# Optimization experiments

Measured on AMD Instinct MI355X. Metric: run time of the kernel, lower is better.

## Reference

```python
"""One inference step of a hybrid decoder trunk (DEPTH layers) for two request groups sharing one set of weights.

Layer i (pre-RMSNorm, plain residual adds):
  h = rmsnorm(x); proj = h @ w_in[i]   (single combined input projection, columns split among all branches)
  branch A: Mamba-2 SSD (depthwise causal conv on x/B/C, grouped B/C, chunked exact scan, SiLU gate + grouped RMSNorm)
  branch B: chunked spatial gating unit: u * (tril(W_s) v + b) per 128-position chunk and per head group
  branch C: multi-scale trailing mean pooling (windows 2/4/8/16 per channel group) minus token, per-group linear, channel scale
  merge: x += (sig(ga)*A@Wa + sig(gb)*B@Wb + sig(gc)*C@Wc) @ w_out[i]
  x += SwiGLU(rmsnorm(x));  x += (p[i] @ w_ple_up[i]) * sigmoid(rmsnorm(x) @ w_ple_gate[i])
Final RMSNorm.

Inputs: x_prompt (BATCH, SEQ, D_MODEL), x_sample (DEC_BATCH, DEC_SEQ, D_MODEL),
  state_conv (DEPTH, DEC_BATCH, SSD_CONV-1, SSD_CONV_DIM)   last pre-conv x/B/C rows,
  state_ssm  (DEPTH, DEC_BATCH, SSD_HEADS, SSD_HEAD_DIM, SSD_STATE)  SSD recurrent state,
  state_pool (DEPTH, DEC_BATCH, POOL_BUF, POOL_WIDTH)  last 15 pooling-branch input rows,
  p_prompt (DEPTH, BATCH, SEQ, PLE_DIM), p_sample (DEPTH, DEC_BATCH, DEC_SEQ, PLE_DIM), then weights.
Output tuple:
  (y_prompt (BATCH, SEQ, D_MODEL), y_sample (DEC_BATCH, DEC_SEQ, D_MODEL),
   conv_prompt (DEPTH, BATCH, SSD_CONV-1, SSD_CONV_DIM), ssm_prompt (DEPTH, BATCH, SSD_HEADS, SSD_HEAD_DIM, SSD_STATE),
   pool_prompt (DEPTH, BATCH, POOL_BUF, POOL_WIDTH), sgu_v_prompt (DEPTH, BATCH, SGU_CHUNK, SGU_WIDTH)  v rows of the last chunk,
   conv_sample (DEPTH, DEC_BATCH, SSD_CONV-1, SSD_CONV_DIM), ssm_sample (DEPTH, DEC_BATCH, SSD_HEADS, SSD_HEAD_DIM, SSD_STATE),
   pool_sample (DEPTH, DEC_BATCH, POOL_BUF, POOL_WIDTH), sgu_v_sample (DEPTH, DEC_BATCH, DEC_SEQ, SGU_WIDTH)  v rows of the open chunk)
"""
import math
import jax, jax.numpy as jnp
from jax import lax

D_MODEL = 1024
BATCH = 8
SEQ = 2048
DEPTH = 4
DEC_BATCH = 128
DEC_SEQ = 8
PAST_LEN = 16384

SSD_HEAD_DIM = 64
SSD_HEADS = D_MODEL // SSD_HEAD_DIM
SSD_INNER = SSD_HEADS * SSD_HEAD_DIM
SSD_GROUPS = 2
SSD_STATE = 128
SSD_CONV = 4
SSD_CHUNK = 128
SSD_CONV_DIM = SSD_INNER + 2 * SSD_GROUPS * SSD_STATE
DT_MIN = 0.001
DT_MAX = 0.1
SGU_WIDTH = D_MODEL // 2
SGU_GROUPS = 4
SGU_CHUNK = 128
SGU_GW = SGU_WIDTH // SGU_GROUPS
POOL_WIDTH = D_MODEL // 2
POOL_WINDOWS = (2, 4, 8, 16)
POOL_GROUPS = len(POOL_WINDOWS)
POOL_GW = POOL_WIDTH // POOL_GROUPS
POOL_BUF = max(POOL_WINDOWS) - 1
D_FF = -(-8 * D_MODEL // (3 * 256)) * 256
PLE_DIM = 256
N_BRANCH = 3
EPS = 1e-6
O_Z = 0
O_XBC = O_Z + SSD_INNER
O_DT = O_XBC + SSD_CONV_DIM
O_UV = O_DT + SSD_HEADS
O_POOL = O_UV + 2 * SGU_WIDTH
O_GATE = O_POOL + POOL_WIDTH
IN_DIM = O_GATE + N_BRANCH * D_MODEL


def rmsnorm(x, g):
    xf = x.astype(jnp.float32)
    y = xf * lax.rsqrt(jnp.mean(xf * xf, axis=-1, keepdims=True) + EPS)
    return (y * g.astype(jnp.float32)).astype(x.dtype)


def segsum(a):
    cs = jnp.cumsum(a, axis=-1)
    diff = cs[..., :, None] - cs[..., None, :]
    T = a.shape[-1]
    mask = jnp.tril(jnp.ones((T, T), dtype=bool))
    return jnp.where(mask, diff, -jnp.inf)


def ssd_scan(xdt, da, b, c, h0):
    n, L, H, P = xdt.shape
    G, N = b.shape[2], b.shape[3]
    R = H // G
    Q = min(SSD_CHUNK, L)
    Lp = -(-L // Q) * Q
    pad = Lp - L
    if pad:
        pw = ((0, 0), (0, pad), (0, 0), (0, 0))
        xdt = jnp.pad(xdt, pw)
        b = jnp.pad(b, pw)
        c = jnp.pad(c, pw)
        da = jnp.pad(da, ((0, 0), (0, pad), (0, 0)))
    nc = Lp // Q
    X = xdt.reshape(n, nc, Q, G, R, P)
    A = da.reshape(n, nc, Q, G, R).transpose(0, 3, 4, 1, 2)
    Bc = b.reshape(n, nc, Q, G, N)
    Cc = c.reshape(n, nc, Q, G, N)
    A_cs = jnp.cumsum(A, axis=-1)
    Lmat = jnp.exp(segsum(A))
    CB = jnp.einsum('bclgn,bcsgn->bgcls', Cc, Bc)
    y_diag = jnp.einsum('bgrcls,bcsgrp->bclgrp', CB[:, :, None] * Lmat, X)
    decay_states = jnp.exp(A_cs[..., -1:] - A_cs)
    states = jnp.einsum('bclgn,bgrcl,bclgrp->bcgrpn', Bc, decay_states, X)
    states = jnp.concatenate([h0.reshape(n, 1, G, R, P, N), states], axis=1)
    chunk_tot = jnp.pad(A_cs[..., -1], ((0, 0), (0, 0), (0, 0), (1, 0)))
    decay_chunk = jnp.exp(segsum(chunk_tot))
    new_states = jnp.einsum('bgrzc,bcgrpn->bzgrpn', decay_chunk, states)
    prev_states, final = new_states[:, :-1], new_states[:, -1]
    y_off = jnp.einsum('bclgn,bcgrpn,bgrcl->bclgrp', Cc, prev_states, jnp.exp(A_cs))
    y = (y_diag + y_off).reshape(n, Lp, H, P)[:, :L]
    return y, final.reshape(n, H, P, N)


def ssd_branch(z, xbc, dt_raw, conv_buf, h0, conv_w, conv_b, dt_bias, a_log, d_skip, norm_g):
    n, L, _ = xbc.shape
    dtype = xbc.dtype
    f32 = jnp.float32
    xp = jnp.concatenate([conv_buf.astype(dtype), xbc], axis=1)
    new_conv = xp[:, -(SSD_CONV - 1):]
    acc = xp[:, 0:L] * conv_w[0]
    for k in range(1, SSD_CONV):
        acc = acc + xp[:, k:k + L] * conv_w[k]
    xbc_c = jax.nn.silu((acc + conv_b).astype(f32))
    xs = xbc_c[..., :SSD_INNER].reshape(n, L, SSD_HEADS, SSD_HEAD_DIM)
    bs = xbc_c[..., SSD_INNER:SSD_INNER + SSD_GROUPS * SSD_STATE].reshape(n, L, SSD_GROUPS, SSD_STATE)
    cs = xbc_c[..., SSD_INNER + SSD_GROUPS * SSD_STATE:].reshape(n, L, SSD_GROUPS, SSD_STATE)
    dt = jax.nn.softplus(dt_raw.astype(f32) + dt_bias.astype(f32))
    a = -jnp.exp(a_log.astype(f32))
    y, h_last = ssd_scan(xs * dt[..., None], dt * a, bs, cs, h0.astype(f32))
    y = y + d_skip.astype(f32)[:, None] * xs
    y = y.reshape(n, L, SSD_INNER) * jax.nn.silu(z.astype(f32))
    yg = y.reshape(n, L, SSD_GROUPS, SSD_INNER // SSD_GROUPS)
    yg = yg * lax.rsqrt(jnp.mean(yg * yg, axis=-1, keepdims=True) + EPS)
    y = yg.reshape(n, L, SSD_INNER) * norm_g.astype(f32)
    return y.astype(dtype), new_conv, h_last.astype(h0.dtype)


def sgu_branch(uv, ln_g, ln_b, w_sp, b_sp):
    n, L, _ = uv.shape
    dtype = uv.dtype
    f32 = jnp.float32
    a = jax.nn.gelu(uv.astype(f32))
    u, v = a[..., :SGU_WIDTH], a[..., SGU_WIDTH:]
    mu = jnp.mean(v, axis=-1, keepdims=True)
    var = jnp.mean(jnp.square(v - mu), axis=-1, keepdims=True)
    vn = (v - mu) * lax.rsqrt(var + EPS) * ln_g.astype(f32) + ln_b.astype(f32)
    Lp = -(-L // SGU_CHUNK) * SGU_CHUNK
    vp = jnp.pad(vn, ((0, 0), (0, Lp - L), (0, 0)))
    vc = vp.reshape(n, Lp // SGU_CHUNK, SGU_CHUNK, SGU_GROUPS, SGU_GW)
    wm = w_sp.astype(f32) * jnp.tril(jnp.ones((SGU_CHUNK, SGU_CHUNK), f32))
    s = jnp.einsum('gts,bcsgd->bctgd', wm, vc) + b_sp.astype(f32).T[None, None, :, :, None]
    s = s.reshape(n, Lp, SGU_WIDTH)[:, :L]
    return (u * s).astype(dtype), vn.astype(dtype)


def pool_branch(xc, buf, start, pool_w, pool_scale):
    n, L, C = xc.shape
    f32 = jnp.float32
    xf = xc.astype(f32)
    xp = jnp.concatenate([buf.astype(f32), xf], axis=1)
    new_buf = xp[:, -POOL_BUF:].astype(xc.dtype)
    cs = jnp.concatenate([jnp.zeros((n, 1, C), f32), jnp.cumsum(xp, axis=1)], axis=1)
    pos = start + jnp.arange(L)
    means = []
    for g, w in enumerate(POOL_WINDOWS):
        sl = slice(g * POOL_GW, (g + 1) * POOL_GW)
        hi = cs[:, POOL_BUF + 1:POOL_BUF + 1 + L, sl]
        lo = cs[:, POOL_BUF + 1 - w:POOL_BUF + 1 - w + L, sl]
        cnt = jnp.minimum(pos + 1, w).astype(f32)
        means.append((hi - lo) / cnt[None, :, None])
    pooled = jnp.concatenate(means, axis=-1)
    d = (pooled - xf).reshape(n, L, POOL_GROUPS, POOL_GW)
    y = jnp.einsum('blgc,gcd->blgd', d, pool_w.astype(f32)).reshape(n, L, C) * pool_scale.astype(f32)
    return y.astype(xc.dtype), new_buf


def trunk(x, p, conv_state, ssm_state, pool_state, start, W):
    (norm_mix, w_in, conv_w, conv_b, dt_bias, a_log, d_skip, ssd_norm, sgu_ln_g, sgu_ln_b,
     w_spatial, b_spatial, pool_w, pool_scale, w_br_a, w_br_b, w_br_c, w_out, norm_ffn,
     w_gate_up, w_down, norm_ple, w_ple_gate, w_ple_up, final_norm) = W
    n, L, _ = x.shape
    v_from = ((start + L - 1) // SGU_CHUNK) * SGU_CHUNK - start
    convs, ssms, pools, vrows = [], [], [], []
    for i in range(DEPTH):
        h = rmsnorm(x, norm_mix[i])
        proj = h @ w_in[i]
        ya, c_new, s_new = ssd_branch(proj[..., O_Z:O_XBC], proj[..., O_XBC:O_DT], proj[..., O_DT:O_UV],
                                      conv_state[i], ssm_state[i], conv_w[i], conv_b[i], dt_bias[i],
                                      a_log[i], d_skip[i], ssd_norm[i])
        yb, v_new = sgu_branch(proj[..., O_UV:O_POOL], sgu_ln_g[i], sgu_ln_b[i], w_spatial[i], b_spatial[i])
        yc, p_new = pool_branch(proj[..., O_POOL:O_GATE], pool_state[i], start, pool_w[i], pool_scale[i])
        g = jax.nn.sigmoid(proj[..., O_GATE:].astype(jnp.float32)).astype(x.dtype)
        merged = (g[..., :D_MODEL] * (ya @ w_br_a[i])
                  + g[..., D_MODEL:2 * D_MODEL] * (yb @ w_br_b[i])
                  + g[..., 2 * D_MODEL:] * (yc @ w_br_c[i]))
        x = x + merged @ w_out[i]
        h = rmsnorm(x, norm_ffn[i])
        gu = h @ w_gate_up[i]
        x = x + (jax.nn.silu(gu[..., :D_FF]) * gu[..., D_FF:]) @ w_down[i]
        h = rmsnorm(x, norm_ple[i])
        x = x + (p[i] @ w_ple_up[i]) * jax.nn.sigmoid(h @ w_ple_gate[i])
        convs.append(c_new)
        ssms.append(s_new)
        pools.append(p_new)
        vrows.append(v_new[:, v_from:])
    y = rmsnorm(x, final_norm)
    return y, jnp.stack(convs), jnp.stack(ssms), jnp.stack(pools), jnp.stack(vrows)


def setup_inputs(seed: int = 0) -> dict:
    key = jax.random.key(seed)
    keys = list(jax.random.split(key, 32))
    f32 = jnp.float32

    def nrm(k, shape, scale):
        return jax.random.normal(k, shape, f32) * scale

    x_prompt = nrm(keys[0], (BATCH, SEQ, D_MODEL), 1.0)
    x_sample = nrm(keys[1], (DEC_BATCH, DEC_SEQ, D_MODEL), 1.0)
    state_conv = nrm(keys[2], (DEPTH, DEC_BATCH, SSD_CONV - 1, SSD_CONV_DIM), 1.0)
    state_ssm = nrm(keys[3], (DEPTH, DEC_BATCH, SSD_HEADS, SSD_HEAD_DIM, SSD_STATE), 0.3)
    state_pool = nrm(keys[4], (DEPTH, DEC_BATCH, POOL_BUF, POOL_WIDTH), 1.0)
    p_prompt = nrm(keys[5], (DEPTH, BATCH, SEQ, PLE_DIM), 1.0)
    p_sample = nrm(keys[6], (DEPTH, DEC_BATCH, DEC_SEQ, PLE_DIM), 1.0)
    norm_mix = 1.0 + nrm(keys[7], (DEPTH, D_MODEL), 0.02)
    w_in = nrm(keys[8], (DEPTH, D_MODEL, IN_DIM), D_MODEL ** -0.5)
    conv_w = nrm(keys[9], (DEPTH, SSD_CONV, SSD_CONV_DIM), SSD_CONV ** -0.5)
    conv_b = nrm(keys[10], (DEPTH, SSD_CONV_DIM), 0.02)
    dt0 = jnp.exp(jax.random.uniform(keys[11], (DEPTH, SSD_HEADS), f32, math.log(DT_MIN), math.log(DT_MAX)))
    dt_bias = dt0 + jnp.log(-jnp.expm1(-dt0))
    a_log = jnp.log(jax.random.uniform(keys[12], (DEPTH, SSD_HEADS), f32, 1.0, 16.0))
    d_skip = 1.0 + nrm(keys[13], (DEPTH, SSD_HEADS), 0.02)
    ssd_norm = 1.0 + nrm(keys[14], (DEPTH, SSD_INNER), 0.02)
    sgu_ln_g = 1.0 + nrm(keys[15], (DEPTH, SGU_WIDTH), 0.02)
    sgu_ln_b = nrm(keys[16], (DEPTH, SGU_WIDTH), 0.02)
    w_spatial = nrm(keys[17], (DEPTH, SGU_GROUPS, SGU_CHUNK, SGU_CHUNK), SGU_CHUNK ** -0.5)
    b_spatial = 1.0 + nrm(keys[18], (DEPTH, SGU_GROUPS, SGU_CHUNK), 0.02)
    pool_w = nrm(keys[19], (DEPTH, POOL_GROUPS, POOL_GW, POOL_GW), POOL_GW ** -0.5)
    pool_scale = 1.0 + nrm(keys[20], (DEPTH, POOL_WIDTH), 0.02)
    w_br_a = nrm(keys[21], (DEPTH, SSD_INNER, D_MODEL), SSD_INNER ** -0.5)
    w_br_b = nrm(keys[22], (DEPTH, SGU_WIDTH, D_MODEL), SGU_WIDTH ** -0.5)
    w_br_c = nrm(keys[23], (DEPTH, POOL_WIDTH, D_MODEL), POOL_WIDTH ** -0.5)
    w_out = nrm(keys[24], (DEPTH, D_MODEL, D_MODEL), D_MODEL ** -0.5)
    norm_ffn = 1.0 + nrm(keys[25], (DEPTH, D_MODEL), 0.02)
    w_gate_up = nrm(keys[26], (DEPTH, D_MODEL, 2 * D_FF), D_MODEL ** -0.5)
    w_down = nrm(keys[27], (DEPTH, D_FF, D_MODEL), D_FF ** -0.5)
    norm_ple = 1.0 + nrm(keys[28], (DEPTH, D_MODEL), 0.02)
    w_ple_gate = nrm(keys[29], (DEPTH, D_MODEL, D_MODEL), D_MODEL ** -0.5)
    w_ple_up = nrm(keys[30], (DEPTH, PLE_DIM, D_MODEL), PLE_DIM ** -0.5)
    final_norm = 1.0 + nrm(keys[31], (D_MODEL,), 0.02)
    return {'x_prompt': x_prompt, 'x_sample': x_sample, 'state_conv': state_conv, 'state_ssm': state_ssm,
            'state_pool': state_pool, 'p_prompt': p_prompt, 'p_sample': p_sample, 'norm_mix': norm_mix,
            'w_in': w_in, 'conv_w': conv_w, 'conv_b': conv_b, 'dt_bias': dt_bias, 'a_log': a_log,
            'd_skip': d_skip, 'ssd_norm': ssd_norm, 'sgu_ln_g': sgu_ln_g, 'sgu_ln_b': sgu_ln_b,
            'w_spatial': w_spatial, 'b_spatial': b_spatial, 'pool_w': pool_w, 'pool_scale': pool_scale,
            'w_br_a': w_br_a, 'w_br_b': w_br_b, 'w_br_c': w_br_c, 'w_out': w_out, 'norm_ffn': norm_ffn,
            'w_gate_up': w_gate_up, 'w_down': w_down, 'norm_ple': norm_ple, 'w_ple_gate': w_ple_gate,
            'w_ple_up': w_ple_up, 'final_norm': final_norm}


def reference(x_prompt, x_sample, state_conv, state_ssm, state_pool, p_prompt, p_sample, norm_mix, w_in,
              conv_w, conv_b, dt_bias, a_log, d_skip, ssd_norm, sgu_ln_g, sgu_ln_b, w_spatial, b_spatial,
              pool_w, pool_scale, w_br_a, w_br_b, w_br_c, w_out, norm_ffn, w_gate_up, w_down, norm_ple,
              w_ple_gate, w_ple_up, final_norm):
    W = (norm_mix, w_in, conv_w, conv_b, dt_bias, a_log, d_skip, ssd_norm, sgu_ln_g, sgu_ln_b,
         w_spatial, b_spatial, pool_w, pool_scale, w_br_a, w_br_b, w_br_c, w_out, norm_ffn,
         w_gate_up, w_down, norm_ple, w_ple_gate, w_ple_up, final_norm)
    dt = x_prompt.dtype
    zero_conv = jnp.zeros((DEPTH, BATCH, SSD_CONV - 1, SSD_CONV_DIM), dt)
    zero_ssm = jnp.zeros((DEPTH, BATCH, SSD_HEADS, SSD_HEAD_DIM, SSD_STATE), dt)
    zero_pool = jnp.zeros((DEPTH, BATCH, POOL_BUF, POOL_WIDTH), dt)
    y_prompt, conv_p, ssm_p, pool_p, v_p = trunk(x_prompt, p_prompt, zero_conv, zero_ssm, zero_pool, 0, W)
    y_sample, conv_s, ssm_s, pool_s, v_s = trunk(x_sample, p_sample, state_conv, state_ssm, state_pool,
                                                 PAST_LEN, W)
    return (y_prompt, y_sample, conv_p, ssm_p, pool_p, v_p, conv_s, ssm_s, pool_s, v_s)
```

## Files before the change

kernel.hip:

```cpp
#include <hip/hip_runtime.h>
#include <hip/hip_cooperative_groups.h>
#include <cstdio>
namespace cg = cooperative_groups;

#define LAS __attribute__((address_space(3)))
typedef unsigned short bf16_t;
typedef unsigned char uchar;
typedef short bf16x8 __attribute__((ext_vector_type(8)));
typedef float f32x4 __attribute__((ext_vector_type(4)));
typedef unsigned u32x4 __attribute__((ext_vector_type(4)));
typedef unsigned u32x2 __attribute__((ext_vector_type(2)));

#ifndef MULTI_LAUNCH
#define MULTI_LAUNCH 0
#endif

constexpr int MT = 17408, MPR = 16384, DM = 1024, NPROJ = 7168, NIN = 7424, DFF = 2816;
constexpr float EPS = 1e-6f;
constexpr int NTHR = 512;
constexpr int LDS_BYTES = 141312;
constexpr int C_Z = 0, C_XBC = 1024, C_U = 2560, C_V = 3072, C_POOL = 3584, C_GA = 4096, C_GB = 5120, C_GC = 6144;
constexpr size_t al256(size_t x) { return (x + 255) & ~(size_t)255; }
constexpr size_t WS_WIN = 0;
constexpr size_t WS_WBR = WS_WIN + (size_t)4 * NIN * 1024 * 2;
constexpr size_t WS_WOUT = WS_WBR + (size_t)4 * 1024 * 2048 * 2;
constexpr size_t WS_WGU = WS_WOUT + (size_t)4 * 1024 * 1024 * 2;
constexpr size_t WS_WDN = WS_WGU + (size_t)4 * 5632 * 1024 * 2;
constexpr size_t WS_WPG = WS_WDN + (size_t)4 * 1024 * 2816 * 2;
constexpr size_t WS_WPU = WS_WPG + (size_t)4 * 1024 * 1024 * 2;
constexpr size_t WS_X = WS_WPU + (size_t)4 * 1024 * 256 * 2;
constexpr size_t WS_XN = WS_X + (size_t)MT * 1024 * 4;
constexpr size_t WS_RSS = WS_XN + (size_t)MT * 1024 * 2;
constexpr size_t WS_PROJ = al256(WS_RSS + (size_t)13 * MT * 16 * 4);
constexpr size_t WS_DT = WS_PROJ + (size_t)MT * NPROJ * 2;
constexpr size_t WS_Y = WS_DT + (size_t)MT * 16 * 4;
constexpr size_t WS_SSQ = WS_Y + (size_t)MT * 2048 * 2;
constexpr size_t WS_MRG = WS_SSQ + (size_t)MT * 16 * 4;
constexpr size_t WS_ACT = WS_MRG + (size_t)MT * 1024 * 2;
constexpr size_t WS_UP = WS_ACT + (size_t)MT * DFF * 2;
constexpr size_t WS_PBF = WS_UP + (size_t)4 * MT * 1024 * 2;
constexpr size_t WS_XN2 = WS_PBF + (size_t)4 * MT * 256 * 2;
constexpr size_t WS_BAR = WS_XN2 + (size_t)MT * 1024 * 2;
constexpr size_t WS_END = WS_BAR + 16384;
constexpr size_t O_Y = 0;
constexpr size_t O_CONVP = (size_t)MT * 1024;
constexpr size_t O_SSMP = O_CONVP + (size_t)4 * 8 * 3 * 1536;
constexpr size_t O_POOLP = O_SSMP + (size_t)4 * 8 * 16 * 64 * 128;
constexpr size_t O_VP = O_POOLP + (size_t)4 * 8 * 15 * 512;
constexpr size_t O_CONVS = O_VP + (size_t)4 * 8 * 128 * 512;
constexpr size_t O_SSMS = O_CONVS + (size_t)4 * 128 * 3 * 1536;
constexpr size_t O_POOLS = O_SSMS + (size_t)4 * 128 * 16 * 64 * 128;
constexpr size_t O_VS = O_POOLS + (size_t)4 * 128 * 15 * 512;
constexpr size_t O_END = O_VS + (size_t)4 * 128 * 8 * 512;

struct Params {
    const float* in[32];
    float* out;
    uchar* ws;
    int ph_lo, ph_hi;
};
enum { I_XP = 0, I_XS, I_SCONV, I_SSSM, I_SPOOL, I_PP, I_PS, I_NMIX, I_WIN, I_CONVW, I_CONVB, I_DTB, I_ALOG, I_DSKIP, I_SSDN, I_LNG, I_LNB, I_WSP, I_BSP,
       I_POOLW, I_POOLS, I_WBRA, I_WBRB, I_WBRC, I_WOUT, I_NFFN, I_WGU, I_WDN, I_NPLE, I_WPG, I_WPU, I_FN };


__device__ __forceinline__ int launder_s(int i) { asm volatile("" : "+s"(i)); return i; }
__device__ __forceinline__ int launder_v(int i) { asm volatile("" : "+v"(i)); return i; }
template <class T> __device__ __forceinline__ T* launder_p(T* p) { asm volatile("" : "+s"(p)); return p; }
__device__ __forceinline__ size_t launder_z() { size_t z = 0; asm volatile("" : "+s"(z)); return z; }
typedef const float __attribute__((address_space(1)))* gcf_t;
#define PIN(i) ((const float*)(gcf_t)(P.in[launder_s(i)]))
#define TIDX launder_v((int)threadIdx.x)
#define BIDX launder_s((int)blockIdx.x)
#define GDIM launder_s((int)gridDim.x)
__device__ __forceinline__ unsigned cvt_pk_bf16(float lo, float hi) { unsigned r; asm("v_cvt_pk_bf16_f32 %0, %1, %2" : "=v"(r) : "v"(lo), "v"(hi)); return r; }
__device__ __forceinline__ float bf_lo(unsigned w) { return __uint_as_float(w << 16); }
__device__ __forceinline__ float bf_hi(unsigned w) { return __uint_as_float(w & 0xffff0000u); }
__device__ __forceinline__ float bf1(bf16_t b) { return __uint_as_float(((unsigned)b) << 16); }
__device__ __forceinline__ float frcp(float x) { return __builtin_amdgcn_rcpf(x); }
__device__ __forceinline__ float sigmoidf_(float x) { return frcp(1.0f + __expf(-x)); }
__device__ __forceinline__ float siluf_(float x) { return x * sigmoidf_(x); }
__device__ __forceinline__ float gelu_tanh(float x) { const float u = 1.5957691216057308f * (x + 0.044715f * x * x * x); return x * sigmoidf_(u); }
__device__ __forceinline__ float softplusf_(float x) { return x > 20.f ? x : log1pf(__expf(x)); }
__device__ __forceinline__ float shx(float v, int m) { return __shfl_xor(v, m, 64); }

__device__ __forceinline__ float rownorm(const float* rssp, int row) {
    const f32x4 a = *(const f32x4*)(rssp + (size_t)row * 16), b = *(const f32x4*)(rssp + (size_t)row * 16 + 4), c = *(const f32x4*)(rssp + (size_t)row * 16 + 8), d = *(const f32x4*)(rssp + (size_t)row * 16 + 12);
    const float s = ((a[0] + a[1]) + (a[2] + a[3])) + ((b[0] + b[1]) + (b[2] + b[3])) + ((c[0] + c[1]) + (c[2] + c[3])) + ((d[0] + d[1]) + (d[2] + d[3]));
    return rsqrtf(s * (1.0f / 1024.0f) + EPS);
}
constexpr int BM = 256, BK = 64, HALF = 128, HTB = HALF * BK * 2, NXCD = 8, WGM = 8;
__device__ __forceinline__ int lds_byte(int r, int c) { const int st = (r >> 4) * 2 + (c >> 5), rr = r & 15, cc = c & 31, ob = rr * 64 + cc * 2; return st * 1024 + (ob ^ (((ob >> 9) & 1) << 5)); }
__device__ __forceinline__ void stage_rc(int b, int& R, int& C) { const int st = b / 1024, sb = b % 1024, swz = sb ^ (((sb >> 9) & 1) << 5); R = (st >> 1) * 16 + swz / 64; C = (st & 1) * 32 + (swz % 64) / 2; }

struct Unit { int pm, pn, seg, lay; };
enum { EPI_UP = 0, EPI_P1, EPI_P3, EPI_P4, EPI_P5, EPI_P6, EPI_P7 };

struct GPh {
    const bf16_t* A; const bf16_t* Bt; int lda, ldb, K, nM, nN, nseg, nlay; size_t a_lay, b_lay;
    int G, c;
    const float* rss; float* rss_next; const float* gnext; float* X; bf16_t* XN; bf16_t* O; float* DT; const bf16_t* PROJ; const float* SSQ; const bf16_t* UPB;
    __device__ __forceinline__ bool next(int i, Unit& u) const {
        const int tiles = nM * nN; const long L = (long)(i / nseg) * G + c; if (L >= (long)tiles * nlay) return false;
        u.seg = i % nseg; u.lay = (int)(L / tiles); int wgid = (int)(L % tiles);
        { const int q = tiles / NXCD, r = tiles % NXCD, xcd = wgid % NXCD, off = wgid / NXCD; wgid = (xcd < r ? xcd * (q + 1) : r * (q + 1) + (xcd - r) * q) + off; }
        const int nig = WGM * nN, gid = wgid / nig, fm = gid * WGM, gsz = (nM - fm) < WGM ? (nM - fm) : WGM;
        u.pm = fm + ((wgid % nig) % gsz); u.pn = (wgid % nig) / gsz; return true;
    }
    __device__ __forceinline__ const char* pa(const Unit& u) const { return (const char*)(A + u.lay * a_lay + (size_t)u.pm * BM * lda + (size_t)u.seg * K); }
    __device__ __forceinline__ const char* pb(const Unit& u) const { return (const char*)(Bt + u.lay * b_lay + (size_t)u.pn * BM * ldb + (size_t)u.seg * K); }
};

template <int EPI>
__device__ __forceinline__ void epilogue(const GPh& P, f32x4 (&acc)[2][2][4][2], const Unit& u, int, int, int, int) {
    const int tid_ = TIDX, wid_ = tid_ >> 6, wr = wid_ >> 2, wc = wid_ & 3, fr = tid_ & 15, fq = (tid_ >> 4) & 3;
    const int row0 = u.pm * BM + wr * 64 + fr, col0 = u.pn * BM + wc * 32 + 4 * fq;
    if constexpr (EPI == EPI_UP) {
        bf16_t* O = P.O + (size_t)u.lay * MT * 1024;
#pragma unroll
        for (int ai = 0; ai < 2; ++ai)
#pragma unroll
            for (int m = 0; m < 4; ++m) { const int row = row0 + ai * HALF + m * 16;
#pragma unroll
                for (int bj = 0; bj < 2; ++bj)
#pragma unroll
                    for (int n = 0; n < 2; ++n) { const int col = col0 + bj * HALF + n * 16; const f32x4 v = acc[ai][bj][m][n];
                        u32x2 o; o.x = cvt_pk_bf16(v[0], v[1]); o.y = cvt_pk_bf16(v[2], v[3]); *(u32x2*)(O + (size_t)row * 1024 + col) = o; } }
    } else if constexpr (EPI == EPI_P1) {
        const int pn = u.pn;
#pragma unroll
        for (int ai = 0; ai < 2; ++ai)
#pragma unroll
            for (int m = 0; m < 4; ++m) { const int row = row0 + ai * HALF + m * 16; const float r = rownorm(P.rss, row);
#pragma unroll
                for (int bj = 0; bj < 2; ++bj)
#pragma unroll
                    for (int n = 0; n < 2; ++n) { const int col = col0 + bj * HALF + n * 16; f32x4 v = acc[ai][bj][m][n] * r;
                        if (pn == 28) { if (col - NPROJ < 16) *(f32x4*)(P.DT + (size_t)row * 16 + (col - NPROJ)) = v; }
                        else {
                            if (pn >= 10 && pn < 14) { v[0] = gelu_tanh(v[0]); v[1] = gelu_tanh(v[1]); v[2] = gelu_tanh(v[2]); v[3] = gelu_tanh(v[3]); }
                            else if (pn >= 16) { v[0] = sigmoidf_(v[0]); v[1] = sigmoidf_(v[1]); v[2] = sigmoidf_(v[2]); v[3] = sigmoidf_(v[3]); }
                            u32x2 o; o.x = cvt_pk_bf16(v[0], v[1]); o.y = cvt_pk_bf16(v[2], v[3]); *(u32x2*)(P.O + (size_t)row * NPROJ + col) = o; } } }
    } else if constexpr (EPI == EPI_P3) {
        const int seg = u.seg;
#pragma unroll
        for (int ai = 0; ai < 2; ++ai)
#pragma unroll
            for (int m = 0; m < 4; ++m) { const int row = row0 + ai * HALF + m * 16;
                float rs0 = 1.f, rs1 = 1.f;
                if (seg < 2) { const f32x4 a0 = *(const f32x4*)(P.SSQ + (size_t)row * 16), a1 = *(const f32x4*)(P.SSQ + (size_t)row * 16 + 4), b0 = *(const f32x4*)(P.SSQ + (size_t)row * 16 + 8), b1 = *(const f32x4*)(P.SSQ + (size_t)row * 16 + 12);
                    rs0 = rsqrtf((a0[0] + a0[1] + a0[2] + a0[3] + a1[0] + a1[1] + a1[2] + a1[3]) * (1.0f / 512.0f) + EPS);
                    rs1 = rsqrtf((b0[0] + b0[1] + b0[2] + b0[3] + b1[0] + b1[1] + b1[2] + b1[3]) * (1.0f / 512.0f) + EPS); }
                const bf16_t* prow = P.PROJ + (size_t)row * NPROJ;
#pragma unroll
                for (int bj = 0; bj < 2; ++bj)
#pragma unroll
                    for (int n = 0; n < 2; ++n) { const int col = col0 + bj * HALF + n * 16; f32x4 v = acc[ai][bj][m][n];
                        if (seg == 0) { v = v * (rs0 * frcp(rs1)); acc[ai][bj][m][n] = v; }
                        else if (seg == 1) { const u32x2 ga = *(const u32x2*)(prow + C_GA + col), gb = *(const u32x2*)(prow + C_GB + col);
                            v[0] *= rs1 * bf_lo(ga.x) * frcp(bf_lo(gb.x)); v[1] *= rs1 * bf_hi(ga.x) * frcp(bf_hi(gb.x)); v[2] *= rs1 * bf_lo(ga.y) * frcp(bf_lo(gb.y)); v[3] *= rs1 * bf_hi(ga.y) * frcp(bf_hi(gb.y)); acc[ai][bj][m][n] = v; }
                        else if (seg == 2) { const u32x2 ga = *(const u32x2*)(prow + C_GB + col), gb = *(const u32x2*)(prow + C_GC + col);
                            v[0] *= bf_lo(ga.x) * frcp(bf_lo(gb.x)); v[1] *= bf_hi(ga.x) * frcp(bf_hi(gb.x)); v[2] *= bf_lo(ga.y) * frcp(bf_lo(gb.y)); v[3] *= bf_hi(ga.y) * frcp(bf_hi(gb.y)); acc[ai][bj][m][n] = v; }
                        else { const u32x2 gc = *(const u32x2*)(prow + C_GC + col);
                            u32x2 o; o.x = cvt_pk_bf16(v[0] * bf_lo(gc.x), v[1] * bf_hi(gc.x)); o.y = cvt_pk_bf16(v[2] * bf_lo(gc.y), v[3] * bf_hi(gc.y)); *(u32x2*)(P.O + (size_t)row * 1024 + col) = o; } } }
    } else if constexpr (EPI == EPI_P5) {
#pragma unroll
        for (int ai = 0; ai < 2; ++ai)
#pragma unroll
            for (int m = 0; m < 4; ++m) { const int row = row0 + ai * HALF + m * 16; const float r = rownorm(P.rss, row);
#pragma unroll
                for (int bj = 0; bj < 2; ++bj) { const f32x4 g = acc[ai][bj][m][0] * r, uu = acc[ai][bj][m][1] * r;
                    const int ocol = 16 * (8 * u.pn + 4 * bj + wc) + 4 * fq;
                    u32x2 o; o.x = cvt_pk_bf16(siluf_(g[0]) * uu[0], siluf_(g[1]) * uu[1]); o.y = cvt_pk_bf16(siluf_(g[2]) * uu[2], siluf_(g[3]) * uu[3]);
                    *(u32x2*)(P.O + (size_t)row * DFF + ocol) = o; } }
    } else {
#pragma unroll
        for (int ai = 0; ai < 2; ++ai)
#pragma unroll
            for (int m = 0; m < 4; ++m) { const int row = row0 + ai * HALF + m * 16; float ss = 0.f; float r7 = 0.f;
                if constexpr (EPI == EPI_P7) r7 = rownorm(P.rss, row);
#pragma unroll
                for (int bj = 0; bj < 2; ++bj)
#pragma unroll
                    for (int n = 0; n < 2; ++n) { const int col = col0 + bj * HALF + n * 16; f32x4 v = acc[ai][bj][m][n];
                        f32x4 xv = *(const f32x4*)(P.X + (size_t)row * 1024 + col);
                        if constexpr (EPI == EPI_P7) { const u32x2 up = *(const u32x2*)(P.UPB + (size_t)row * 1024 + col);
                            xv[0] += bf_lo(up.x) * sigmoidf_(v[0] * r7); xv[1] += bf_hi(up.x) * sigmoidf_(v[1] * r7); xv[2] += bf_lo(up.y) * sigmoidf_(v[2] * r7); xv[3] += bf_hi(up.y) * sigmoidf_(v[3] * r7); }
                        else xv += v;
                        *(f32x4*)(P.X + (size_t)row * 1024 + col) = xv;
                        ss += xv[0] * xv[0] + xv[1] * xv[1] + xv[2] * xv[2] + xv[3] * xv[3];
                        const f32x4 gn = *(const f32x4*)(P.gnext + col);
                        u32x2 o; o.x = cvt_pk_bf16(xv[0] * gn[0], xv[1] * gn[1]); o.y = cvt_pk_bf16(xv[2] * gn[2], xv[3] * gn[3]); *(u32x2*)(P.XN + (size_t)row * 1024 + col) = o; }
                ss += shx(ss, 16); ss += shx(ss, 32);
                if (fq == 0) P.rss_next[(size_t)row * 16 + u.pn * 4 + wc] = ss; }
    }
}

template <int EPI>
__device__ __forceinline__ void gemm_phase(LAS uchar* lds, const GPh& P) {
    const int tid = TIDX, wid = __builtin_amdgcn_readfirstlane(tid >> 6), lane = tid & 63, wr = wid >> 2, wc = wid & 3, fr = lane & 15, fq = lane >> 4;
    const int K = P.K, nt = K / BK;
    unsigned voffA[2], voffB[2];
#pragma unroll
    for (int i = 0; i < 2; ++i) { int R, C; stage_rc(tid * 16 + i * 8192, R, C); voffA[i] = (unsigned)(R * P.lda + C) * 2u; voffB[i] = (unsigned)(R * P.ldb + C) * 2u; }
    const size_t kstep = (size_t)(BK * 2);
    const size_t hstepA = (size_t)HALF * P.lda * 2, hstepB = (size_t)HALF * P.ldb * 2;
    const unsigned ldsw = (unsigned)wid * 1024u;
    const int aoff = lds_byte(wr * 64 + fr, fq * 8), boff = lds_byte(wc * 32 + fr, fq * 8);
#define PG8_SA(b, h) (((b) * 2 + (h)) * HTB)
#define PG8_SB(b, h) ((4 + (b) * 2 + (h)) * HTB)
#define PG8_STAGE(bufoff, gbase, voff) do { _Pragma("unroll") for (int _i = 0; _i < 2; ++_i) \
        __builtin_amdgcn_global_load_lds((const unsigned*)((const char*)(gbase) + (voff)[_i]), (LAS unsigned*)(lds + (bufoff) + ldsw + _i * 8192), 16, 0, 0); } while (0)
#define PG8_LDA(dst, b, h) do { _Pragma("unroll") for (int m = 0; m < 4; ++m) _Pragma("unroll") for (int k = 0; k < 2; ++k) dst[m][k] = *(const LAS bf16x8*)(lds + PG8_SA(b, h) + aoff + m * 2048 + k * 1024); } while (0)
#define PG8_LDB(dst, b, h) do { _Pragma("unroll") for (int n = 0; n < 2; ++n) _Pragma("unroll") for (int k = 0; k < 2; ++k) dst[n][k] = *(const LAS bf16x8*)(lds + PG8_SB(b, h) + boff + n * 2048 + k * 1024); } while (0)
#define PG8_MMA(ai, bj, At, Bt) do { __builtin_amdgcn_s_setprio(1); _Pragma("unroll") for (int m = 0; m < 4; ++m) _Pragma("unroll") for (int n = 0; n < 2; ++n) _Pragma("unroll") for (int k = 0; k < 2; ++k) \
        acc[ai][bj][m][n] = __builtin_amdgcn_mfma_f32_16x16x32_bf16(Bt[n][k], At[m][k], acc[ai][bj][m][n], 0, 0, 0); __builtin_amdgcn_s_setprio(0); } while (0)
#define PG8_WAIT_V(n) asm volatile("s_waitcnt vmcnt(" #n ")" ::: "memory")
#define PG8_WAIT_L(n) asm volatile("s_waitcnt lgkmcnt(" #n ")" ::: "memory")
#define PG8_BAR __builtin_amdgcn_s_barrier()
#define PG8_SCHED __builtin_amdgcn_sched_barrier(0)
    Unit cur, nxt; int ui = 0;
    if (!P.next(0, cur)) return;
    f32x4 acc[2][2][4][2];
#pragma unroll
    for (int a = 0; a < 2; ++a)
#pragma unroll
        for (int b = 0; b < 2; ++b)
#pragma unroll
            for (int m = 0; m < 4; ++m)
#pragma unroll
                for (int n = 0; n < 2; ++n) acc[a][b][m][n] = (f32x4){0.f, 0.f, 0.f, 0.f};
    bf16x8 At[4][2], B0[2][2], B1[2][2];
    const char* cA = P.pa(cur); const char* cB = P.pb(cur);
    PG8_STAGE(PG8_SB(0, 0), cB, voffB); PG8_STAGE(PG8_SA(0, 0), cA, voffA); PG8_STAGE(PG8_SB(0, 1), cB + hstepB, voffB); PG8_STAGE(PG8_SA(0, 1), cA + hstepA, voffA);
    if (wr == 1) PG8_BAR;
    PG8_WAIT_V(4); PG8_BAR;
    PG8_STAGE(PG8_SB(1, 0), cB + kstep, voffB); PG8_STAGE(PG8_SA(1, 0), cA + kstep, voffA); PG8_STAGE(PG8_SB(1, 1), cB + hstepB + kstep, voffB);
    PG8_WAIT_V(6); PG8_BAR;
    for (;;) {
        const bool has_next = P.next(ui + 1, nxt);
        const char* nA = has_next ? P.pa(nxt) : cA; const char* nB = has_next ? P.pb(nxt) : cB;
        for (int t = 0; t < nt; t += 2) {
            const bool last = (t == nt - 2);
            const char* a1 = cA + (size_t)(t + 1) * kstep;
            const char* a2 = last ? nA : cA + (size_t)(t + 2) * kstep; const char* b2 = last ? nB : cB + (size_t)(t + 2) * kstep;
            const char* a3 = a2 + kstep; const char* b3 = b2 + kstep;
            PG8_LDB(B0, 0, 0); PG8_SCHED; PG8_LDA(At, 0, 0); PG8_STAGE(PG8_SA(1, 1), a1 + hstepA, voffA);
            PG8_WAIT_L(8); PG8_BAR; PG8_WAIT_L(0); PG8_MMA(0, 0, At, B0); PG8_BAR; PG8_SCHED;
            PG8_LDB(B1, 0, 1); PG8_STAGE(PG8_SB(0, 0), b2, voffB);
            PG8_BAR; PG8_WAIT_L(0); PG8_MMA(0, 1, At, B1); PG8_BAR;
            PG8_LDA(At, 0, 1); PG8_STAGE(PG8_SA(0, 0), a2, voffA);
            PG8_BAR; PG8_WAIT_L(0); PG8_MMA(1, 0, At, B0); PG8_BAR; PG8_SCHED;
            PG8_STAGE(PG8_SB(0, 1), b2 + hstepB, voffB);
            PG8_WAIT_V(6); PG8_BAR; PG8_MMA(1, 1, At, B1); PG8_BAR;
            PG8_LDB(B0, 1, 0); PG8_SCHED; PG8_LDA(At, 1, 0); PG8_STAGE(PG8_SA(0, 1), a2 + hstepA, voffA);
            PG8_WAIT_L(8); PG8_BAR; PG8_WAIT_L(0); PG8_MMA(0, 0, At, B0); PG8_BAR; PG8_SCHED;
            PG8_LDB(B1, 1, 1); PG8_STAGE(PG8_SB(1, 0), b3, voffB);
            PG8_BAR; PG8_WAIT_L(0); PG8_MMA(0, 1, At, B1); PG8_BAR;
            PG8_LDA(At, 1, 1); PG8_STAGE(PG8_SA(1, 0), a3, voffA);
            PG8_BAR; PG8_WAIT_L(0); PG8_MMA(1, 0, At, B0); PG8_BAR; PG8_SCHED;
            PG8_STAGE(PG8_SB(1, 1), b3 + hstepB, voffB);
            PG8_WAIT_V(6); PG8_BAR; PG8_MMA(1, 1, At, B1); PG8_BAR;
        }
        epilogue<EPI>(P, acc, cur, wr, wc, fr, fq);
        if (!has_next) break;
        if (EPI != EPI_P3 || cur.seg == 3) {
#pragma unroll
            for (int a = 0; a < 2; ++a)
#pragma unroll
                for (int b = 0; b < 2; ++b)
#pragma unroll
                    for (int m = 0; m < 4; ++m)
#pragma unroll
                        for (int n = 0; n < 2; ++n) acc[a][b][m][n] = (f32x4){0.f, 0.f, 0.f, 0.f};
        }
        cur = nxt; cA = nA; cB = nB; ++ui;
    }
    PG8_WAIT_V(0);
    if (wr == 0) PG8_BAR;
    PG8_BAR;
#undef PG8_SA
#undef PG8_SB
#undef PG8_STAGE
#undef PG8_LDA
#undef PG8_LDB
#undef PG8_MMA
#undef PG8_WAIT_V
#undef PG8_WAIT_L
#undef PG8_BAR
#undef PG8_SCHED
}

template <int NT, int KS>
__device__ __forceinline__ void wmma(const LAS uchar* A, const LAS uchar* B, int pitch, f32x4 (&acc)[NT], int fr, int fq) {
#pragma unroll 1
    for (int ks = 0; ks < KS; ++ks) {
        const bf16x8 a = *(const LAS bf16x8*)(A + fr * pitch + (ks * 32 + fq * 8) * 2);
#pragma unroll
        for (int ni = 0; ni < NT; ++ni) {
            const bf16x8 b = *(const LAS bf16x8*)(B + (ni * 16 + fr) * pitch + (ks * 32 + fq * 8) * 2);
            acc[ni] = __builtin_amdgcn_mfma_f32_16x16x32_bf16(b, a, acc[ni], 0, 0, 0);
        }
    }
}
constexpr int PB = 272;

__device__ __forceinline__ int map_row(int n, int map) {
    if (map == 1) return n < 2560 ? n : (n < 2576 ? 7168 + (n - 2560) : n - 16);
    if (map == 2) { const int up = n >= DFF, nn = up ? n - DFF : n; return 32 * (nn >> 4) + 16 * up + (nn & 15); }
    return n;
}
__device__ __forceinline__ void tr_tile(LAS float* T, const float* src, int N, bf16_t* dst, int ldd, int dcol0, int k0, int n0, int map) {
    const int tid = TIDX;
    __syncthreads();
#pragma unroll
    for (int ps = 0; ps < 2; ++ps) { const int r = ps * 32 + (tid >> 4), c4 = (tid & 15) * 4; const int n = n0 + c4;
        f32x4 v = (f32x4){0.f, 0.f, 0.f, 0.f}; if (n < N) v = *(const f32x4*)(src + (size_t)(k0 + r) * N + n);
        T[r * 65 + c4 + 0] = v[0]; T[r * 65 + c4 + 1] = v[1]; T[r * 65 + c4 + 2] = v[2]; T[r * 65 + c4 + 3] = v[3]; }
    __syncthreads();
    { const int n = tid >> 3, k8 = (tid & 7) * 8;
        if (n0 + n < N) { u32x4 o; float f[8];
#pragma unroll
            for (int j = 0; j < 8; ++j) f[j] = T[(k8 + j) * 65 + n];
            o.x = cvt_pk_bf16(f[0], f[1]); o.y = cvt_pk_bf16(f[2], f[3]); o.z = cvt_pk_bf16(f[4], f[5]); o.w = cvt_pk_bf16(f[6], f[7]);
            *(u32x4*)(dst + (size_t)map_row(n0 + n, map) * ldd + dcol0 + k0 + k8) = o; } }
}

__device__ void phase_pre(LAS uchar* lds, const Params& P) {
    const int tid = TIDX, G = GDIM, bid = BIDX;
    uchar* ws = (P.ws + launder_z());
    LAS float* T = (LAS float*)lds;
    constexpr int T_IN = 16 * 113, T_BRA = 256, T_BRB = 128, T_OUT = 256, T_GU = 16 * 88, T_DN = 44 * 16, T_PG = 256, T_PU = 64;
    constexpr int T_L = T_IN + T_BRA + T_BRB + T_OUT + T_GU + T_DN + T_PG + T_PU;
    for (int job = bid; job < 4 * T_L; job += G) {
        const int l = job / T_L; int j = job % T_L;
        if (j < T_IN) { tr_tile(T, PIN(I_WIN) + (size_t)l * 1024 * 7184, 7184, (bf16_t*)(ws + WS_WIN) + (size_t)l * NIN * 1024, 1024, 0, (j / 113) * 64, (j % 113) * 64, 1); continue; } j -= T_IN;
        if (j < T_BRA) { tr_tile(T, PIN(I_WBRA) + (size_t)l * 1024 * 1024, 1024, (bf16_t*)(ws + WS_WBR) + (size_t)l * 1024 * 2048, 2048, 0, (j / 16) * 64, (j % 16) * 64, 0); continue; } j -= T_BRA;
        if (j < T_BRB) { tr_tile(T, PIN(I_WBRB) + (size_t)l * 512 * 1024, 1024, (bf16_t*)(ws + WS_WBR) + (size_t)l * 1024 * 2048, 2048, 1024, (j / 16) * 64, (j % 16) * 64, 0); continue; } j -= T_BRB;
        if (j < T_OUT) { tr_tile(T, PIN(I_WOUT) + (size_t)l * 1024 * 1024, 1024, (bf16_t*)(ws + WS_WOUT) + (size_t)l * 1024 * 1024, 1024, 0, (j / 16) * 64, (j % 16) * 64, 0); continue; } j -= T_OUT;
        if (j < T_GU) { tr_tile(T, PIN(I_WGU) + (size_t)l * 1024 * 5632, 5632, (bf16_t*)(ws + WS_WGU) + (size_t)l * 5632 * 1024, 1024, 0, (j / 88) * 64, (j % 88) * 64, 2); continue; } j -= T_GU;
        if (j < T_DN) { tr_tile(T, PIN(I_WDN) + (size_t)l * DFF * 1024, 1024, (bf16_t*)(ws + WS_WDN) + (size_t)l * 1024 * DFF, DFF, 0, (j / 16) * 64, (j % 16) * 64, 0); continue; } j -= T_DN;
        if (j < T_PG) { tr_tile(T, PIN(I_WPG) + (size_t)l * 1024 * 1024, 1024, (bf16_t*)(ws + WS_WPG) + (size_t)l * 1024 * 1024, 1024, 0, (j / 16) * 64, (j % 16) * 64, 0); continue; } j -= T_PG;
        tr_tile(T, PIN(I_WPU) + (size_t)l * 256 * 1024, 1024, (bf16_t*)(ws + WS_WPU) + (size_t)l * 1024 * 256, 256, 0, (j / 16) * 64, (j % 16) * 64, 0);
    }
    {
        LAS float* PW = (LAS float*)lds;
        LAS float* WC = (LAS float*)(lds + 128 * 129 * 4);
        for (int job = bid; job < 4 * 4 * 16; job += G) {
            const int l = job >> 6, g = (job >> 4) & 3, n0 = (job & 15) * 64;
            __syncthreads();
            for (int e = tid; e < 128 * 128; e += NTHR) { const int c = e >> 7, d = e & 127; PW[c * 129 + d] = PIN(I_POOLW)[((size_t)(l * 4 + g) * 128 + c) * 128 + d] * PIN(I_POOLS)[l * 512 + g * 128 + d]; }
            for (int e = tid; e < 128 * 64; e += NTHR) { const int d = e >> 6, n = e & 63; WC[d * 64 + n] = PIN(I_WBRC)[((size_t)l * 512 + g * 128 + d) * 1024 + n0 + n]; }
            __syncthreads();
            const int c = tid & 127, nq = (tid >> 7) * 16;
            float a[16];
#pragma unroll
            for (int i = 0; i < 16; ++i) a[i] = 0.f;
            for (int d = 0; d < 128; ++d) { const float pw = PW[c * 129 + d];
#pragma unroll
                for (int i = 0; i < 16; ++i) a[i] += pw * WC[d * 64 + nq + i]; }
            bf16_t* dst = (bf16_t*)(ws + WS_WBR) + (size_t)l * 1024 * 2048;
#pragma unroll
            for (int i = 0; i < 16; ++i) dst[(size_t)(n0 + nq + i) * 2048 + 1536 + g * 128 + c] = (bf16_t)(cvt_pk_bf16(a[i], 0.f) & 0xffffu);
        }
    }
    {
        const int lane = tid & 63, wv = tid >> 6;
        float* X = (float*)(ws + WS_X); bf16_t* XN = (bf16_t*)(ws + WS_XN); float* RSS = (float*)(ws + WS_RSS);
        const float* g0 = PIN(I_NMIX);
        for (int row = bid * 8 + wv; row < MT; row += G * 8) {
            const float* src = row < MPR ? PIN(I_XP) + (size_t)row * 1024 : PIN(I_XS) + (size_t)(row - MPR) * 1024;
            float ss = 0.f;
#pragma unroll
            for (int i = 0; i < 4; ++i) { const int col = i * 256 + lane * 4; const f32x4 v = *(const f32x4*)(src + col); const f32x4 gg = *(const f32x4*)(g0 + col);
                *(f32x4*)(X + (size_t)row * 1024 + col) = v; ss += v[0] * v[0] + v[1] * v[1] + v[2] * v[2] + v[3] * v[3];
                u32x2 o; o.x = cvt_pk_bf16(v[0] * gg[0], v[1] * gg[1]); o.y = cvt_pk_bf16(v[2] * gg[2], v[3] * gg[3]); *(u32x2*)(XN + (size_t)row * 1024 + col) = o; }
#pragma unroll
            for (int s = 1; s < 64; s <<= 1) ss += shx(ss, s);
            if (lane < 16) RSS[(size_t)row * 16 + lane] = lane == 0 ? ss : 0.f;
        }
    }
    {
        bf16_t* PBF = (bf16_t*)(ws + WS_PBF);
        const size_t n4 = (size_t)4 * MT * 256 / 4;
        for (size_t i = (size_t)bid * NTHR + tid; i < n4; i += (size_t)G * NTHR) {
            const size_t e = i * 4; const int l = (int)(e / ((size_t)MT * 256)); const size_t rem = e % ((size_t)MT * 256); const int row = (int)(rem >> 8), col = (int)(rem & 255);
            const float* src = row < MPR ? PIN(I_PP) + ((size_t)l * MPR + row) * 256 + col : PIN(I_PS) + ((size_t)l * 1024 + (row - MPR)) * 256 + col;
            const f32x4 v = *(const f32x4*)src; u32x2 o; o.x = cvt_pk_bf16(v[0], v[1]); o.y = cvt_pk_bf16(v[2], v[3]); *(u32x2*)(PBF + e) = o;
        }
    }
}

constexpr int L_CS = 0, L_BS = 34816, L_BDT = 69632, L_XT = 104448, L_SB = 121856, L_SC = 139264;
__device__ __forceinline__ int xbc_chan(int cc, int h, int g) { return cc < 64 ? h * 64 + cc : (cc < 192 ? 1024 + g * 128 + (cc - 64) : 1280 + g * 128 + (cc - 192)); }

__device__ void ssd_prompt(LAS uchar* lds, const Params& P, int l, int b, int h) {
    const int tid = TIDX, lane = tid & 63, w = tid >> 6, fr = lane & 15, fq = lane >> 4, g = h >> 3;
    const bf16_t* PROJ = (const bf16_t*)((P.ws + launder_z()) + WS_PROJ); const float* DT = (const float*)((P.ws + launder_z()) + WS_DT);
    bf16_t* Y = (bf16_t*)((P.ws + launder_z()) + WS_Y); float* SSQ = (float*)((P.ws + launder_z()) + WS_SSQ);
    LAS float* acs = (LAS float*)(lds + L_SC); LAS float* dtv = acs + 128; LAS float* eacs = acs + 256; LAS float* decdt = acs + 384;
    const float a_h = -__expf(PIN(I_ALOG)[l * 16 + h]), dtb = PIN(I_DTB)[l * 16 + h], Dh = PIN(I_DSKIP)[l * 16 + h];
    f32x4 S[4];
#pragma unroll
    for (int i = 0; i < 4; ++i) S[i] = (f32x4){0.f, 0.f, 0.f, 0.f};
    const int cg = tid % 40, rsg = tid / 40; const int ch = xbc_chan(cg * 8, h, g);
    for (int c = 0; c < 16; ++c) {
        const int grow0 = b * 2048 + c * 128;
        __syncthreads();
        if (w == 0) {
            const float r0 = DT[(size_t)(grow0 + 2 * lane) * 16 + h], r1 = DT[(size_t)(grow0 + 2 * lane + 1) * 16 + h];
            const float d0 = softplusf_(r0 + dtb), d1 = softplusf_(r1 + dtb); const float a0 = d0 * a_h, a1 = d1 * a_h;
            float inc = a0 + a1;
#pragma unroll
            for (int s = 1; s < 64; s <<= 1) { const float o = __shfl_up(inc, s, 64); if (lane >= s) inc += o; }
            const float tot = __shfl(inc, 63, 64); const float c1 = inc, c0 = inc - a1;
            acs[2 * lane] = c0; acs[2 * lane + 1] = c1; dtv[2 * lane] = d0; dtv[2 * lane + 1] = d1;
            eacs[2 * lane] = __expf(c0); eacs[2 * lane + 1] = __expf(c1); decdt[2 * lane] = __expf(tot - c0) * d0; decdt[2 * lane + 1] = __expf(tot - c1) * d1;
        }
        __syncthreads();
        if (tid < 320) {
    float cw[4][8], cbv[8];
#pragma unroll
        for (int k = 0; k < 4; ++k) { const f32x4 a = *(const f32x4*)(PIN(I_CONVW) + (size_t)(l * 4 + k) * 1536 + ch), cc = *(const f32x4*)(PIN(I_CONVW) + (size_t)(l * 4 + k) * 1536 + ch + 4);
            cw[k][0] = a[0]; cw[k][1] = a[1]; cw[k][2] = a[2]; cw[k][3] = a[3]; cw[k][4] = cc[0]; cw[k][5] = cc[1]; cw[k][6] = cc[2]; cw[k][7] = cc[3]; }
        const f32x4 a = *(const f32x4*)(PIN(I_CONVB) + (size_t)l * 1536 + ch), cc = *(const f32x4*)(PIN(I_CONVB) + (size_t)l * 1536 + ch + 4);
        cbv[0] = a[0]; cbv[1] = a[1]; cbv[2] = a[2]; cbv[3] = a[3]; cbv[4] = cc[0]; cbv[5] = cc[1]; cbv[6] = cc[2]; cbv[7] = cc[3];
            const int lr0 = rsg * 16;
            float hx[3][8];
#pragma unroll
            for (int k = 0; k < 3; ++k) { const int pos = c * 128 + lr0 - 3 + k;
                u32x4 v = (u32x4){0u, 0u, 0u, 0u}; if (pos >= 0) v = *(const u32x4*)(PROJ + (size_t)(b * 2048 + pos) * NPROJ + C_XBC + ch);
                hx[k][0] = bf_lo(v.x); hx[k][1] = bf_hi(v.x); hx[k][2] = bf_lo(v.y); hx[k][3] = bf_hi(v.y); hx[k][4] = bf_lo(v.z); hx[k][5] = bf_hi(v.z); hx[k][6] = bf_lo(v.w); hx[k][7] = bf_hi(v.w); }
#pragma unroll 1
            for (int t2 = 0; t2 < 8; ++t2) {
                const int lr = lr0 + 2 * t2;
                const u32x4 v0 = *(const u32x4*)(PROJ + (size_t)(grow0 + lr) * NPROJ + C_XBC + ch), v1 = *(const u32x4*)(PROJ + (size_t)(grow0 + lr + 1) * NPROJ + C_XBC + ch);
                float x0[8], x1[8], o0[8], o1[8];
                x0[0] = bf_lo(v0.x); x0[1] = bf_hi(v0.x); x0[2] = bf_lo(v0.y); x0[3] = bf_hi(v0.y); x0[4] = bf_lo(v0.z); x0[5] = bf_hi(v0.z); x0[6] = bf_lo(v0.w); x0[7] = bf_hi(v0.w);
                x1[0] = bf_lo(v1.x); x1[1] = bf_hi(v1.x); x1[2] = bf_lo(v1.y); x1[3] = bf_hi(v1.y); x1[4] = bf_lo(v1.z); x1[5] = bf_hi(v1.z); x1[6] = bf_lo(v1.w); x1[7] = bf_hi(v1.w);
#pragma unroll
                for (int j = 0; j < 8; ++j) {
                    o0[j] = siluf_(cbv[j] + cw[0][j] * hx[0][j] + cw[1][j] * hx[1][j] + cw[2][j] * hx[2][j] + cw[3][j] * x0[j]);
                    o1[j] = siluf_(cbv[j] + cw[0][j] * hx[1][j] + cw[1][j] * hx[2][j] + cw[2][j] * x0[j] + cw[3][j] * x1[j]);
                    hx[0][j] = hx[2][j]; hx[1][j] = x0[j]; hx[2][j] = x1[j]; }
                if (cg < 8) {
#pragma unroll
                    for (int j = 0; j < 8; ++j) *(LAS unsigned*)(lds + L_XT + (cg * 8 + j) * PB + lr * 2) = cvt_pk_bf16(o0[j], o1[j]);
                } else if (cg < 24) {
                    const int n0 = (cg - 8) * 8; const float s0 = decdt[lr], s1 = decdt[lr + 1];
                    u32x4 q; q.x = cvt_pk_bf16(o0[0], o0[1]); q.y = cvt_pk_bf16(o0[2], o0[3]); q.z = cvt_pk_bf16(o0[4], o0[5]); q.w = cvt_pk_bf16(o0[6], o0[7]); *(LAS u32x4*)(lds + L_BS + lr * PB + n0 * 2) = q;
                    q.x = cvt_pk_bf16(o1[0], o1[1]); q.y = cvt_pk_bf16(o1[2], o1[3]); q.z = cvt_pk_bf16(o1[4], o1[5]); q.w = cvt_pk_bf16(o1[6], o1[7]); *(LAS u32x4*)(lds + L_BS + (lr + 1) * PB + n0 * 2) = q;
#pragma unroll
                    for (int j = 0; j < 8; ++j) *(LAS unsigned*)(lds + L_BDT + (n0 + j) * PB + lr * 2) = cvt_pk_bf16(o0[j] * s0, o1[j] * s1);
                } else {
                    const int n0 = (cg - 24) * 8;
                    u32x4 q; q.x = cvt_pk_bf16(o0[0], o0[1]); q.y = cvt_pk_bf16(o0[2], o0[3]); q.z = cvt_pk_bf16(o0[4], o0[5]); q.w = cvt_pk_bf16(o0[6], o0[7]); *(LAS u32x4*)(lds + L_CS + lr * PB + n0 * 2) = q;
                    q.x = cvt_pk_bf16(o1[0], o1[1]); q.y = cvt_pk_bf16(o1[2], o1[3]); q.z = cvt_pk_bf16(o1[4], o1[5]); q.w = cvt_pk_bf16(o1[6], o1[7]); *(LAS u32x4*)(lds + L_CS + (lr + 1) * PB + n0 * 2) = q;
                }
            }
        }
        __syncthreads();
        {
            f32x4 cb[8];
#pragma unroll
            for (int i = 0; i < 8; ++i) cb[i] = (f32x4){0.f, 0.f, 0.f, 0.f};
            wmma<8, 4>(lds + L_CS + w * 16 * PB, lds + L_BS, PB, cb, fr, fq);
            __syncthreads();
            const int lrow = 16 * w + fr; const float al = acs[lrow];
#pragma unroll
            for (int ni = 0; ni < 8; ++ni) { const int s0 = ni * 16 + 4 * fq; float mv[4];
#pragma unroll
                for (int e = 0; e < 4; ++e) { const int s = s0 + e; const float dd = fminf(al - acs[s], 0.f); mv[e] = (s <= lrow) ? cb[ni][e] * __expf(dd) * dtv[s] : 0.f; }
                u32x2 o; o.x = cvt_pk_bf16(mv[0], mv[1]); o.y = cvt_pk_bf16(mv[2], mv[3]); *(LAS u32x2*)(lds + L_BS + lrow * PB + s0 * 2) = o; }
        }
        {
            f32x4 y[4];
#pragma unroll
            for (int i = 0; i < 4; ++i) y[i] = (f32x4){0.f, 0.f, 0.f, 0.f};
            const int lrow = 16 * w + fr;
            if (c > 0) { wmma<4, 4>(lds + L_CS + w * 16 * PB, lds + L_SB, PB, y, fr, fq); const float ea = eacs[lrow];
#pragma unroll
                for (int i = 0; i < 4; ++i) y[i] = y[i] * ea; }
            wmma<4, 4>(lds + L_BS + w * 16 * PB, lds + L_XT, PB, y, fr, fq);
            const int row = grow0 + lrow; float ssq = 0.f;
#pragma unroll
            for (int ni = 0; ni < 4; ++ni) { const int p0 = ni * 16 + 4 * fq;
                const u32x2 zz = *(const u32x2*)(PROJ + (size_t)row * NPROJ + C_Z + h * 64 + p0);
                const f32x4 ng = *(const f32x4*)(PIN(I_SSDN) + (size_t)l * 1024 + h * 64 + p0);
                float zf[4] = {bf_lo(zz.x), bf_hi(zz.x), bf_lo(zz.y), bf_hi(zz.y)}; float ov[4];
#pragma unroll
                for (int e = 0; e < 4; ++e) { const float xs = bf1(*(const LAS bf16_t*)(lds + L_XT + (p0 + e) * PB + lrow * 2)); const float v = (y[ni][e] + Dh * xs) * siluf_(zf[e]); ssq += v * v; ov[e] = v * ng[e]; }
                u32x2 o; o.x = cvt_pk_bf16(ov[0], ov[1]); o.y = cvt_pk_bf16(ov[2], ov[3]); *(u32x2*)(Y + (size_t)row * 2048 + h * 64 + p0) = o; }
            ssq += shx(ssq, 16); ssq += shx(ssq, 32);
            if (fq == 0) SSQ[(size_t)row * 16 + h] = ssq;
        }
        __syncthreads();
        {
            const float et = eacs[127];
#pragma unroll
            for (int i = 0; i < 4; ++i) S[i] = S[i] * et;
            wmma<4, 4>(lds + L_XT + (w >> 1) * 16 * PB, lds + L_BDT + (w & 1) * 64 * PB, PB, S, fr, fq);
            const int p = (w >> 1) * 16 + fr;
#pragma unroll
            for (int ni = 0; ni < 4; ++ni) { const int n0 = (w & 1) * 64 + ni * 16 + 4 * fq; u32x2 o; o.x = cvt_pk_bf16(S[ni][0], S[ni][1]); o.y = cvt_pk_bf16(S[ni][2], S[ni][3]); *(LAS u32x2*)(lds + L_SB + p * PB + n0 * 2) = o; }
        }
    }
    {
        float* dst = (P.out + launder_z()) + O_SSMP + ((size_t)((l * 8 + b) * 16 + h) * 64) * 128; const int p = (w >> 1) * 16 + fr;
#pragma unroll
        for (int ni = 0; ni < 4; ++ni) { const int n0 = (w & 1) * 64 + ni * 16 + 4 * fq; *(f32x4*)(dst + (size_t)p * 128 + n0) = S[ni]; }
    }
}

__device__ void ssd_sample(LAS uchar* lds, const Params& P, int l, int b, int hp) {
    const int tid = TIDX, half = tid >> 8, t8 = tid & 255, h = hp * 2 + half, g = h >> 3;
    const bf16_t* PROJ = (const bf16_t*)((P.ws + launder_z()) + WS_PROJ); const float* DT = (const float*)((P.ws + launder_z()) + WS_DT);
    bf16_t* Y = (bf16_t*)((P.ws + launder_z()) + WS_Y); float* SSQ = (float*)((P.ws + launder_z()) + WS_SSQ);
    LAS float* xs = (LAS float*)(lds + half * 16384); LAS float* Bv = xs + 512; LAS float* Cv = xs + 1536; LAS float* sdt = xs + 2560; LAS float* sdec = xs + 2568; LAS float* yv = xs + 2576;
    const int row0 = MPR + b * 8;
    __syncthreads();
    for (int cc = t8; cc < 320; cc += 256) {
        const int ch = xbc_chan(cc, h, g);
        float xv[11];
#pragma unroll
        for (int k = 0; k < 3; ++k) xv[k] = PIN(I_SCONV)[((size_t)(l * 128 + b) * 3 + k) * 1536 + ch];
#pragma unroll
        for (int t = 0; t < 8; ++t) xv[3 + t] = bf1(PROJ[(size_t)(row0 + t) * NPROJ + C_XBC + ch]);
        const float w0 = PIN(I_CONVW)[(size_t)(l * 4 + 0) * 1536 + ch], w1 = PIN(I_CONVW)[(size_t)(l * 4 + 1) * 1536 + ch], w2 = PIN(I_CONVW)[(size_t)(l * 4 + 2) * 1536 + ch], w3 = PIN(I_CONVW)[(size_t)(l * 4 + 3) * 1536 + ch];
        const float cb = PIN(I_CONVB)[(size_t)l * 1536 + ch];
#pragma unroll
        for (int t = 0; t < 8; ++t) { const float o = siluf_(cb + w0 * xv[t] + w1 * xv[t + 1] + w2 * xv[t + 2] + w3 * xv[t + 3]);
            if (cc < 64) xs[t * 64 + cc]= o; else if (cc < 192) Bv[t * 128 + cc - 64] = o; else Cv[t * 128 + cc - 192] = o; }
    }
    if (t8 < 8) { const float d = softplusf_(DT[(size_t)(row0 + t8) * 16 + h] + PIN(I_DTB)[l * 16 + h]); sdt[t8] = d; sdec[t8] = __expf(-d * __expf(PIN(I_ALOG)[l * 16 + h])); }
    __syncthreads();
    const int l16 = t8 & 15, pr = t8 >> 4;
    const float* hin = PIN(I_SSSM) + ((size_t)((l * 128 + b) * 16 + h) * 64) * 128;
    float* hout = (P.out + launder_z()) + O_SSMS + ((size_t)((l * 128 + b) * 16 + h) * 64) * 128;
    f32x4 hs[4][2];
#pragma unroll
    for (int pi = 0; pi < 4; ++pi)
#pragma unroll
        for (int it = 0; it < 2; ++it) hs[pi][it] = *(const f32x4*)(hin + (size_t)(pi * 16 + pr) * 128 + it * 64 + l16 * 4);
#pragma unroll 1
    for (int t = 0; t < 8; ++t) {
        const float dec = sdec[t], dtt = sdt[t];
        const f32x4 B0 = *(const LAS f32x4*)(Bv + t * 128 + l16 * 4), B1 = *(const LAS f32x4*)(Bv + t * 128 + 64 + l16 * 4);
        const f32x4 C0 = *(const LAS f32x4*)(Cv + t * 128 + l16 * 4), C1 = *(const LAS f32x4*)(Cv + t * 128 + 64 + l16 * 4);
#pragma unroll
        for (int pi = 0; pi < 4; ++pi) { const float xd = xs[t * 64 + pi * 16 + pr] * dtt;
            hs[pi][0] = hs[pi][0] * dec + B0 * xd; hs[pi][1] = hs[pi][1] * dec + B1 * xd;
            const f32x4 q = hs[pi][0] * C0 + hs[pi][1] * C1; float yp = q[0] + q[1] + q[2] + q[3];
            yp += shx(yp, 1); yp += shx(yp, 2); yp += shx(yp, 4); yp += shx(yp, 8);
            if (l16 == 0) yv[t * 64 + pi * 16 + pr] = yp; }
    }
#pragma unroll
    for (int pi = 0; pi < 4; ++pi)
#pragma unroll
        for (int it = 0; it < 2; ++it) *(f32x4*)(hout + (size_t)(pi * 16 + pr) * 128 + it * 64 + l16 * 4) = hs[pi][it];
    __syncthreads();
    {
        const int t = t8 >> 5, p0 = (t8 & 31) * 2, row = row0 + t; const float Dh = PIN(I_DSKIP)[l * 16 + h];
        const unsigned zz = *(const unsigned*)(PROJ + (size_t)row * NPROJ + C_Z + h * 64 + p0);
        const float v0 = (yv[t * 64 + p0] + Dh * xs[t * 64 + p0]) * siluf_(bf_lo(zz)), v1 = (yv[t * 64 + p0 + 1] + Dh * xs[t * 64 + p0 + 1]) * siluf_(bf_hi(zz));
        float ssq = v0 * v0 + v1 * v1;
        ssq += shx(ssq, 1); ssq += shx(ssq, 2); ssq += shx(ssq, 4); ssq += shx(ssq, 8); ssq += shx(ssq, 16);
        *(unsigned*)(Y + (size_t)row * 2048 + h * 64 + p0) = cvt_pk_bf16(v0 * PIN(I_SSDN)[(size_t)l * 1024 + h * 64 + p0], v1 * PIN(I_SSDN)[(size_t)l * 1024 + h * 64 + p0 + 1]);
        if ((t8 & 31) == 0) SSQ[(size_t)row * 16 + h] = ssq;
    }
}

__device__ void sgu_prompt(LAS uchar* lds, const Params& P, int l, int b, int c, int g) {
    const int tid = TIDX, lane = tid & 63, w = tid >> 6, fr = lane & 15, fq = lane >> 4;
    const bf16_t* PROJ = (const bf16_t*)((P.ws + launder_z()) + WS_PROJ); bf16_t* Y = (bf16_t*)((P.ws + launder_z()) + WS_Y);
    LAS float* smu = (LAS float*)(lds + 69632); LAS float* srs = smu + 128;
    const int grow0 = b * 2048 + c * 128;
    __syncthreads();
    {
        const int r = tid >> 2, q = tid & 3; const bf16_t* src = PROJ + (size_t)(grow0 + r) * NPROJ + C_V + q * 128;
        float s = 0.f, s2 = 0.f;
#pragma unroll
        for (int i = 0; i < 16; ++i) { const u32x4 v = *(const u32x4*)(src + i * 8);
            const float f[8] = {bf_lo(v.x), bf_hi(v.x), bf_lo(v.y), bf_hi(v.y), bf_lo(v.z), bf_hi(v.z), bf_lo(v.w), bf_hi(v.w)};
#pragma unroll
            for (int j = 0; j < 8; ++j) { s += f[j]; s2 += f[j] * f[j]; } }
        s += shx(s, 1); s += shx(s, 2); s2 += shx(s2, 1); s2 += shx(s2, 2);
        const float mu = s * (1.0f / 512.0f), var = fmaxf(s2 * (1.0f / 512.0f) - mu * mu, 0.f);
        if (q == 0) { smu[r] = mu; srs[r] = rsqrtf(var + EPS); }
        const float* wsrc = PIN(I_WSP) + ((size_t)(l * 4 + g) * 128 + r) * 128 + q * 32;
#pragma unroll
        for (int i = 0; i < 4; ++i) { const f32x4 a = *(const f32x4*)(wsrc + i * 8), bb = *(const f32x4*)(wsrc + i * 8 + 4); const int s0 = q * 32 + i * 8;
            u32x4 o; o.x = cvt_pk_bf16(s0 + 0 <= r ? a[0] : 0.f, s0 + 1 <= r ? a[1] : 0.f); o.y = cvt_pk_bf16(s0 + 2 <= r ? a[2] : 0.f, s0 + 3 <= r ? a[3] : 0.f);
            o.z = cvt_pk_bf16(s0 + 4 <= r ? bb[0] : 0.f, s0 + 5 <= r ? bb[1] : 0.f); o.w = cvt_pk_bf16(s0 + 6 <= r ? bb[2] : 0.f, s0 + 7 <= r ? bb[3] : 0.f);
            *(LAS u32x4*)(lds + r * PB + s0 * 2) = o; }
    }
    __syncthreads();
    {
        const int r = tid >> 2, q = tid & 3; const bf16_t* src = PROJ + (size_t)(grow0 + r) * NPROJ + C_V + g * 128 + q * 32;
        const float mu = smu[r], rs = srs[r];
        const float* lg = PIN(I_LNG) + (size_t)l * 512 + g * 128 + q * 32; const float* lb = PIN(I_LNB) + (size_t)l * 512 + g * 128 + q * 32;
        float* vout = (P.out + launder_z()) + O_VP + ((size_t)(l * 8 + b) * 128 + r) * 512 + g * 128 + q * 32;
#pragma unroll
        for (int i = 0; i < 4; ++i) { const u32x4 v = *(const u32x4*)(src + i * 8);
            const float f[8] = {bf_lo(v.x), bf_hi(v.x), bf_lo(v.y), bf_hi(v.y), bf_lo(v.z), bf_hi(v.z), bf_lo(v.w), bf_hi(v.w)}; float vn[8];
#pragma unroll
            for (int j = 0; j < 8; ++j) { vn[j] = (f[j] - mu) * rs * lg[i * 8 + j] + lb[i * 8 + j];
                *(LAS bf16_t*)(lds + 34816 + (q * 32 + i * 8 + j) * PB + r * 2) = (bf16_t)(cvt_pk_bf16(vn[j], 0.f) & 0xffffu); }
            if (c == 15) { *(f32x4*)(vout + i * 8) = (f32x4){vn[0], vn[1], vn[2], vn[3]}; *(f32x4*)(vout + i * 8 + 4) = (f32x4){vn[4], vn[5], vn[6], vn[7]}; } }
    }
    __syncthreads();
    {
        f32x4 acc[8];
#pragma unroll
        for (int i = 0; i < 8; ++i) acc[i] = (f32x4){0.f, 0.f, 0.f, 0.f};
        wmma<8, 4>(lds + w * 16 * PB, lds + 34816, PB, acc, fr, fq);
        const int t = 16 * w + fr, row = grow0 + t; const float bs = PIN(I_BSP)[(size_t)(l * 4 + g) * 128 + t];
#pragma unroll
        for (int ni = 0; ni < 8; ++ni) { const int d0 = ni * 16 + 4 * fq; const u32x2 uu = *(const u32x2*)(PROJ + (size_t)row * NPROJ + C_U + g * 128 + d0);
            u32x2 o; o.x = cvt_pk_bf16(bf_lo(uu.x) * (acc[ni][0] + bs), bf_hi(uu.x) * (acc[ni][1] + bs)); o.y = cvt_pk_bf16(bf_lo(uu.y) * (acc[ni][2] + bs), bf_hi(uu.y) * (acc[ni][3] + bs));
            *(u32x2*)(Y + (size_t)row * 2048 + 1024 + g * 128 + d0) = o; }
    }
}

__device__ void sgu_sample(LAS uchar* lds, const Params& P, int l, int b) {
    const int tid = TIDX, lane = tid & 63, w = tid >> 6, ch = tid, g = ch >> 7;
    const bf16_t* PROJ = (const bf16_t*)((P.ws + launder_z()) + WS_PROJ); bf16_t* Y = (bf16_t*)((P.ws + launder_z()) + WS_Y);
    LAS float* red = (LAS float*)lds;
    const int row0 = MPR + b * 8;
    float v[8], u[8];
#pragma unroll
    for (int s = 0; s < 8; ++s) { v[s] = bf1(PROJ[(size_t)(row0 + s) * NPROJ + C_V + ch]); u[s] = bf1(PROJ[(size_t)(row0 + s) * NPROJ + C_U + ch]); }
    __syncthreads();
#pragma unroll
    for (int s = 0; s < 8; ++s) { float a = v[s], a2 = v[s] * v[s];
#pragma unroll
        for (int m = 1; m < 64; m <<= 1) { a += shx(a, m); a2 += shx(a2, m); }
        if (lane == 0) { red[w * 16 + s] = a; red[w * 16 + 8 + s] = a2; } }
    __syncthreads();
    const float lg = PIN(I_LNG)[(size_t)l * 512 + ch], lb = PIN(I_LNB)[(size_t)l * 512 + ch];
    float vn[8];
#pragma unroll
    for (int s = 0; s < 8; ++s) { float a = 0.f, a2 = 0.f;
#pragma unroll
        for (int ww = 0; ww < 8; ++ww) { a += red[ww * 16 + s]; a2 += red[ww * 16 + 8 + s]; }
        const float mu = a * (1.0f / 512.0f), var = fmaxf(a2 * (1.0f / 512.0f) - mu * mu, 0.f);
        vn[s] = (v[s] - mu) * rsqrtf(var + EPS) * lg + lb;
        (P.out + launder_z())[O_VS + ((size_t)(l * 128 + b) * 8 + s) * 512 + ch] = vn[s]; }
    const float* W = PIN(I_WSP) + (size_t)(l * 4 + g) * 128 * 128; const float* bsp = PIN(I_BSP) + (size_t)(l * 4 + g) * 128;
#pragma unroll
    for (int t = 0; t < 8; ++t) { float o = bsp[t];
#pragma unroll
        for (int s = 0; s <= t; ++s) o += W[t * 128 + s] * vn[s];
        Y[(size_t)(row0 + t) * 2048 + 1024 + ch] = (bf16_t)(cvt_pk_bf16(u[t] * o, 0.f) & 0xffffu); }
}

__device__ void pool_prompt(const Params& P, int tile) {
    const int tid = TIDX, cgp = tid & 63, rsg = tid >> 6, ch0 = cgp * 8, wdw = 2 << (cgp >> 4);
    const bf16_t* PROJ = (const bf16_t*)((P.ws + launder_z()) + WS_PROJ); bf16_t* Y = (bf16_t*)((P.ws + launder_z()) + WS_Y);
    const int b = tile >> 4, pos0 = (tile & 15) * 128 + rsg * 16; const size_t rbase = (size_t)b * 2048;
    float S[8];
#pragma unroll
    for (int j = 0; j < 8; ++j) S[j] = 0.f;
    for (int k = 1; k < wdw; ++k) { const int pos = pos0 - k; if (pos >= 0) { const u32x4 v = *(const u32x4*)(PROJ + (rbase + pos) * NPROJ + C_POOL + ch0);
        S[0] += bf_lo(v.x); S[1] += bf_hi(v.x); S[2] += bf_lo(v.y); S[3] += bf_hi(v.y); S[4] += bf_lo(v.z); S[5] += bf_hi(v.z); S[6] += bf_lo(v.w); S[7] += bf_hi(v.w); } }
#pragma unroll 1
    for (int t = 0; t < 16; ++t) { const int pos = pos0 + t;
        const u32x4 v = *(const u32x4*)(PROJ + (rbase + pos) * NPROJ + C_POOL + ch0);
        const float x[8] = {bf_lo(v.x), bf_hi(v.x), bf_lo(v.y), bf_hi(v.y), bf_lo(v.z), bf_hi(v.z), bf_lo(v.w), bf_hi(v.w)};
        const float ic = 1.0f / (float)min(pos + 1, wdw); float d[8];
#pragma unroll
        for (int j = 0; j < 8; ++j) { S[j] += x[j]; d[j] = S[j] * ic - x[j]; }
        u32x4 o; o.x = cvt_pk_bf16(d[0], d[1]); o.y = cvt_pk_bf16(d[2], d[3]); o.z = cvt_pk_bf16(d[4], d[5]); o.w = cvt_pk_bf16(d[6], d[7]);
        *(u32x4*)(Y + (rbase + pos) * 2048 + 1536 + ch0) = o;
        const int po = pos - wdw + 1;
        if (po >= 0) { const u32x4 q = *(const u32x4*)(PROJ + (rbase + po) * NPROJ + C_POOL + ch0);
            S[0] -= bf_lo(q.x); S[1] -= bf_hi(q.x); S[2] -= bf_lo(q.y); S[3] -= bf_hi(q.y); S[4] -= bf_lo(q.z); S[5] -= bf_hi(q.z); S[6] -= bf_lo(q.w); S[7] -= bf_hi(q.w); } }
}
__device__ void pool_sample(const Params& P, int l, int si) {
    const int tid = TIDX, cgp = tid & 63, ch0 = cgp * 8, wdw = 2 << (cgp >> 4), b = si * 8 + (tid >> 6);
    const bf16_t* PROJ = (const bf16_t*)((P.ws + launder_z()) + WS_PROJ); bf16_t* Y = (bf16_t*)((P.ws + launder_z()) + WS_Y);
    const float* buf = PIN(I_SPOOL) + (size_t)(l * 128 + b) * 15 * 512 + ch0;
    const size_t rbase = (size_t)MPR + b * 8;
    float S[8];
#pragma unroll
    for (int j = 0; j < 8; ++j) S[j] = 0.f;
    for (int k = 1; k < wdw; ++k) { const f32x4 a = *(const f32x4*)(buf + (size_t)(15 - k) * 512), c = *(const f32x4*)(buf + (size_t)(15 - k) * 512 + 4);
        S[0] += a[0]; S[1] += a[1]; S[2] += a[2]; S[3] += a[3]; S[4] += c[0]; S[5] += c[1]; S[6] += c[2]; S[7] += c[3]; }
    const float ic = 1.0f / (float)wdw;
#pragma unroll 1
    for (int t = 0; t < 8; ++t) {
        const u32x4 v = *(const u32x4*)(PROJ + (rbase + t) * NPROJ + C_POOL + ch0);
        const float x[8] = {bf_lo(v.x), bf_hi(v.x), bf_lo(v.y), bf_hi(v.y), bf_lo(v.z), bf_hi(v.z), bf_lo(v.w), bf_hi(v.w)}; float d[8];
#pragma unroll
        for (int j = 0; j < 8; ++j) { S[j] += x[j]; d[j] = S[j] * ic - x[j]; }
        u32x4 o; o.x = cvt_pk_bf16(d[0], d[1]); o.y = cvt_pk_bf16(d[2], d[3]); o.z = cvt_pk_bf16(d[4], d[5]); o.w = cvt_pk_bf16(d[6], d[7]);
        *(u32x4*)(Y + (rbase + t) * 2048 + 1536 + ch0) = o;
        const int po = t - wdw + 1;
        if (po >= 0) { const u32x4 q = *(const u32x4*)(PROJ + (rbase + po) * NPROJ + C_POOL + ch0);
            S[0] -= bf_lo(q.x); S[1] -= bf_hi(q.x); S[2] -= bf_lo(q.y); S[3] -= bf_hi(q.y); S[4] -= bf_lo(q.z); S[5] -= bf_hi(q.z); S[6] -= bf_lo(q.w); S[7] -= bf_hi(q.w); }
        else { const f32x4 a = *(const f32x4*)(buf + (size_t)(15 + po) * 512), c = *(const f32x4*)(buf + (size_t)(15 + po) * 512 + 4);
            S[0] -= a[0]; S[1] -= a[1]; S[2] -= a[2]; S[3] -= a[3]; S[4] -= c[0]; S[5] -= c[1]; S[6] -= c[2]; S[7] -= c[3]; } }
}
constexpr int NC_CP = 8 * 3 * 1536, NC_CS = 128 * 3 * 1536, NC_PP = 8 * 15 * 512, NC_PS = 128 * 15 * 512, NC_ALL = NC_CP + NC_CS + NC_PP + NC_PS;
__device__ void state_copy(const Params& P, int l, int item) {
    const bf16_t* PROJ = (const bf16_t*)((P.ws + launder_z()) + WS_PROJ);
    for (int j = 0; j < 16; ++j) { int e = item * 8192 + j * NTHR + TIDX; if (e >= NC_ALL) return;
        if (e < NC_CP) { const int ch = e % 1536, k = (e / 1536) % 3, b = e / 4608; (P.out + launder_z())[O_CONVP + (size_t)l * NC_CP + e] = bf1(PROJ[(size_t)(b * 2048 + 2045 + k) * NPROJ + C_XBC + ch]); continue; } e -= NC_CP;
        if (e < NC_CS) { const int ch = e % 1536, k = (e / 1536) % 3, b = e / 4608; (P.out + launder_z())[O_CONVS + (size_t)l * NC_CS + e] = bf1(PROJ[(size_t)(MPR + b * 8 + 5 + k) * NPROJ + C_XBC + ch]); continue; } e -= NC_CS;
        if (e < NC_PP) { const int ch = e % 512, k = (e / 512) % 15, b = e / 7680; (P.out + launder_z())[O_POOLP + (size_t)l * NC_PP + e] = bf1(PROJ[(size_t)(b * 2048 + 2033 + k) * NPROJ + C_POOL + ch]); continue; } e -= NC_PP;
        { const int ch = e % 512, k = (e / 512) % 15, b = e / 7680;
          (P.out + launder_z())[O_POOLS + (size_t)l * NC_PS + e] = k < 7 ? PIN(I_SPOOL)[((size_t)(l * 128 + b) * 15 + 8 + k) * 512 + ch] : bf1(PROJ[(size_t)(MPR + b * 8 + (k - 7)) * NPROJ + C_POOL + ch]); }
    }
}

__device__ void phase_mixer(LAS uchar* lds, const Params& P, int l) {
    const int G = GDIM, bid = BIDX;
    constexpr int N_B = 1024, N_C = 512, N_D = 128, N_E = 128, N_E2 = 16, N_F = (NC_ALL + 8191) / 8192;
    constexpr int N_REST = N_B + N_C + N_D + N_E + N_E2 + N_F;
    int start, step;
    if (G > 128) { if (bid < 128) { ssd_prompt(lds, P, l, bid >> 4, bid & 15); start = -1; step = 1; } else { start = bid - 128; step = G - 128; } }
    else { for (int i = bid; i < 128; i += G) ssd_prompt(lds, P, l, i >> 4, i & 15); start = bid; step = G; }
    if (start < 0) return;
    for (int it = start; it < N_REST; it += step) {
        int j = it;
        if (j < N_C) { sgu_prompt(lds, P, l, j >> 6, (j >> 2) & 15, j & 3); continue; } j -= N_C;
        if (j < N_B) { ssd_sample(lds, P, l, j >> 3, j & 7); continue; } j -= N_B;
        if (j < N_D) { sgu_sample(lds, P, l, j); continue; } j -= N_D;
        if (j < N_E) { pool_prompt(P, j); continue; } j -= N_E;
        if (j < N_E2) { pool_sample(P, l, j); continue; } j -= N_E2;
        state_copy(P, l, j);
    }
}


#define XB_TMO      128
#define XB_XCNT(j)  (256  + 64 * (j))
#define XB_XSUB(j)  (1280 + 64 * (j))
#define XB_XGEN(j)  (2304 + 64 * (j))
#define XB_TOP      3328
#define XB_TOPGEN   3392
#define XCD_BAR_WORDS 3456
#define XB_SPIN_CAP (1u << 20)
__device__ __forceinline__ unsigned xb_ld(unsigned* p)              { return __hip_atomic_load(p, __ATOMIC_RELAXED, __HIP_MEMORY_SCOPE_AGENT); }
__device__ __forceinline__ unsigned xb_add(unsigned* p, unsigned v) { return __hip_atomic_fetch_add(p, v, __ATOMIC_RELAXED, __HIP_MEMORY_SCOPE_AGENT); }
__device__ __forceinline__ unsigned xb_xcc_id() { return (unsigned)__builtin_amdgcn_s_getreg((3 << 11) | 20) & 0xFu; }
#define XB_SPIN(cond, bar) do { unsigned _sp = 0; while (cond) { __builtin_amdgcn_s_sleep(1); \
    if ((++_sp & 255u) == 0u) { if (xb_ld(&(bar)[XB_TMO])) break; if (_sp > XB_SPIN_CAP) { atomicAdd(&(bar)[XB_TMO], 1u); break; } } } } while (0)
struct XcdBarrier { unsigned* bar; unsigned x; volatile LAS unsigned* st; };
__device__ __forceinline__ XcdBarrier xcd_barrier_post(unsigned* bar, volatile LAS unsigned* st) {
    XcdBarrier b; b.bar = bar; b.x = xb_xcc_id(); b.st = st;
    if (threadIdx.x == 0) (void)xb_add(&bar[XB_XCNT(b.x)], 1u);
    return b;
}
__device__ __forceinline__ void xcd_barrier_complete(unsigned* bar, unsigned x, unsigned& nloc, unsigned& nx) {
    const unsigned G = gridDim.x * gridDim.y * gridDim.z;
    unsigned sum, cnt, mine, sp = 0u;
    for (;;) {
        sum = 0u; cnt = 0u; mine = 0u;
#pragma unroll
        for (unsigned j = 0; j < 16; ++j) { const unsigned c = xb_ld(&bar[XB_XCNT(j)]); sum += c; cnt += (c > 0u) ? 1u : 0u; mine = (j == x) ? c : mine; }
        if (sum == G) break;
        __builtin_amdgcn_s_sleep(1);
        if ((++sp & 255u) == 0u) { if (xb_ld(&bar[XB_TMO])) break; if (sp > XB_SPIN_CAP) { atomicAdd(&bar[XB_TMO], 1u); break; } }
    }
    nloc = mine > 0u ? mine : 1u; nx = cnt > 0u ? cnt : 1u;
}
__device__ __forceinline__ void xcd_barrier(const XcdBarrier& b) {
    asm volatile("s_waitcnt vmcnt(0)" ::: "memory");
    __syncthreads();
    if (threadIdx.x == 0) {
        unsigned* bar = b.bar;
        __builtin_amdgcn_s_waitcnt(0);
        unsigned nloc = b.st[0], nx = b.st[1];
        if (nloc == 0u) { xcd_barrier_complete(bar, b.x, nloc, nx); b.st[0] = nloc; b.st[1] = nx; }
        const unsigned old = xb_add(&bar[XB_XSUB(b.x)], 1u);
        const unsigned gen = old / nloc;
        if (old + 1u == (gen + 1u) * nloc) {
            __builtin_amdgcn_fence(__ATOMIC_RELEASE, "agent");
            asm volatile("s_waitcnt vmcnt(0)" ::: "memory");
            const unsigned og = xb_add(&bar[XB_TOP], 1u);
            const unsigned tg = og / nx;
            if (og + 1u == (tg + 1u) * nx) xb_add(&bar[XB_TOPGEN], 1u);
            else XB_SPIN(xb_ld(&bar[XB_TOPGEN]) == tg, bar);
            __builtin_amdgcn_fence(__ATOMIC_ACQUIRE, "agent");
            xb_add(&bar[XB_XGEN(b.x)], 1u);
            asm volatile("s_waitcnt vmcnt(0)" ::: "memory");
        } else {
            XB_SPIN(xb_ld(&bar[XB_XGEN(b.x)]) == gen, bar);
            __builtin_amdgcn_fence(__ATOMIC_ACQUIRE, "agent");
            asm volatile("s_waitcnt vmcnt(0)" ::: "memory");
        }
    }
    __syncthreads();
}

__device__ __forceinline__ void run_phase(LAS uchar* lds, const Params& P, int ph) {
    uchar* ws = (P.ws + launder_z());
    float* RSS = (float*)(ws + WS_RSS);
    if (ph == 0) { phase_pre(lds, P); return; }
    if (ph == 30) {
        const int tid = TIDX, lane = tid & 63, wv = tid >> 6; const float* X = (const float*)(ws + WS_X); const float* fg = PIN(I_FN);
        for (int row = BIDX * 8 + wv; row < MT; row += GDIM * 8) { const float r = rownorm(RSS + (size_t)12 * MT * 16, row);
#pragma unroll
            for (int i = 0; i < 4; ++i) { const int col = i * 256 + lane * 4; const f32x4 v = *(const f32x4*)(X + (size_t)row * 1024 + col), gg = *(const f32x4*)(fg + col);
                *(f32x4*)((P.out + launder_z()) + O_Y + (size_t)row * 1024 + col) = (f32x4){v[0] * r * gg[0], v[1] * r * gg[1], v[2] * r * gg[2], v[3] * r * gg[3]}; } }
        return; }
    const int l = ph >= 2 ? (ph - 2) / 7 : 0, s = ph >= 2 ? (ph - 2) % 7 : -1;
    if (s == 1) { phase_mixer(lds, P, l); return; }
    bf16_t* xn_cur = (bf16_t*)(ws + ((l & 1) ? WS_XN2 : WS_XN)); bf16_t* xn_alt = (bf16_t*)(ws + ((l & 1) ? WS_XN : WS_XN2));
#define GINIT GPh g; g.G = GDIM; g.c = BIDX; g.nseg = 1; g.nlay = 1; g.a_lay = 0; g.b_lay = 0; g.nM = MT / 256; \
    g.rss = nullptr; g.rss_next = nullptr; g.gnext = nullptr; g.X = (float*)(ws + WS_X); g.XN = xn_alt; g.O = nullptr; g.DT = (float*)(ws + WS_DT); \
    g.PROJ = (const bf16_t*)(ws + WS_PROJ); g.SSQ = (const float*)(ws + WS_SSQ); g.UPB = nullptr; \
    g.A = xn_cur; g.lda = 1024; g.ldb = 1024; g.K = 1024; g.nN = 4;
    switch (s) {
    case -1: { GINIT g.A = (const bf16_t*)(ws + WS_PBF); g.Bt = (const bf16_t*)(ws + WS_WPU); g.lda = 256; g.ldb = 256; g.K = 256; g.nlay = 4; g.a_lay = (size_t)MT * 256; g.b_lay = (size_t)1024 * 256;
        g.O = (bf16_t*)(ws + WS_UP); gemm_phase<EPI_UP>(lds, g); } break;
    case 0: { GINIT g.Bt = (const bf16_t*)(ws + WS_WIN) + (size_t)l * NIN * 1024; g.nN = NIN / 256;
        g.rss = RSS + (size_t)(3 * l) * MT * 16; g.O = (bf16_t*)(ws + WS_PROJ); gemm_phase<EPI_P1>(lds, g); } break;
    case 2: { GINIT g.A = (const bf16_t*)(ws + WS_Y); g.Bt = (const bf16_t*)(ws + WS_WBR) + (size_t)l * 1024 * 2048; g.lda = 2048; g.ldb = 2048; g.K = 512; g.nseg = 4;
        g.O = (bf16_t*)(ws + WS_MRG); gemm_phase<EPI_P3>(lds, g); } break;
    case 3: { GINIT g.A = (const bf16_t*)(ws + WS_MRG); g.Bt = (const bf16_t*)(ws + WS_WOUT) + (size_t)l * 1024 * 1024;
        g.rss_next = RSS + (size_t)(3 * l + 1) * MT * 16; g.gnext = PIN(I_NFFN) + (size_t)l * 1024; gemm_phase<EPI_P4>(lds, g); } break;
    case 4: { GINIT g.A = xn_alt; g.Bt = (const bf16_t*)(ws + WS_WGU) + (size_t)l * 5632 * 1024; g.nN = 22;
        g.rss = RSS + (size_t)(3 * l + 1) * MT * 16; g.O = (bf16_t*)(ws + WS_ACT); gemm_phase<EPI_P5>(lds, g); } break;
    case 5: { GINIT g.A = (const bf16_t*)(ws + WS_ACT); g.Bt = (const bf16_t*)(ws + WS_WDN) + (size_t)l * 1024 * DFF; g.lda = DFF; g.ldb = DFF; g.K = DFF;
        g.XN = xn_cur; g.rss_next = RSS + (size_t)(3 * l + 2) * MT * 16; g.gnext = PIN(I_NPLE) + (size_t)l * 1024; gemm_phase<EPI_P6>(lds, g); } break;
    default: { GINIT g.Bt = (const bf16_t*)(ws + WS_WPG) + (size_t)l * 1024 * 1024;
        g.rss = RSS + (size_t)(3 * l + 2) * MT * 16; g.rss_next = RSS + (size_t)(3 * l + 3) * MT * 16; g.gnext = l < 3 ? PIN(I_NMIX) + (size_t)(l + 1) * 1024 : PIN(I_FN);
        g.UPB = (const bf16_t*)(ws + WS_UP) + (size_t)l * MT * 1024; gemm_phase<EPI_P7>(lds, g); } break;
    }
#undef GINIT
}

__global__ void __launch_bounds__(NTHR, 2) hybrid_fwd(Params P) {
    extern __shared__ __attribute__((aligned(16))) uchar smem[];
    LAS uchar* lds = (LAS uchar*)smem;
    cg::grid_group grid = cg::this_grid();
    volatile LAS unsigned* st = (volatile LAS unsigned*)(lds + LDS_BYTES);
    if (threadIdx.x < 4) st[threadIdx.x] = 0u;
    __syncthreads();
    const XcdBarrier xbar = xcd_barrier_post((unsigned*)(P.ws + WS_BAR), st);
    for (int ph = P.ph_lo; ph < P.ph_hi; ++ph) {
        int nrep_ = 1;
#ifdef PROBE_REP
        { const int s_ = ph >= 2 && ph < 30 ? (ph - 2) % 7 : (ph == 0 ? 7 : (ph == 1 ? 8 : 9)); if ((PROBE_REP >> s_) & 1) nrep_ = 2; }
#endif
#pragma unroll 1
        for (int r_ = 0; r_ < nrep_; ++r_) { run_phase(lds, P, ph); __syncthreads(); }
        if (ph + 1 < P.ph_hi) {
            if (ph == P.ph_lo) {
                asm volatile("s_waitcnt vmcnt(0)" ::: "memory");
                __syncthreads();
                if (threadIdx.x < 64) { __builtin_amdgcn_fence(__ATOMIC_RELEASE, "agent"); asm volatile("s_waitcnt vmcnt(0)" ::: "memory"); }
                __syncthreads();
                grid.sync();
                if (threadIdx.x < 64) { __builtin_amdgcn_fence(__ATOMIC_ACQUIRE, "agent"); asm volatile("s_waitcnt vmcnt(0)" ::: "memory"); }
                __syncthreads();
            } else xcd_barrier(xbar);
        }
    }
}

extern "C" void kernel_launch(void* const* d_in, const int* in_sizes, int n_in, void* d_out, int out_size, void* d_ws, size_t ws_size, hipStream_t stream) {
    static int grid = 0;
    if (grid == 0) {
        if (n_in != 32 || (size_t)out_size != O_END || ws_size < WS_END) { fprintf(stderr, "kernel_launch: shape mismatch n_in %d out %d (want %zu) ws %zu (want %zu)\n", n_in, out_size, (size_t)O_END, ws_size, (size_t)WS_END); grid = -1; return; }
        int dev = 0, cus = 0, per_cu = 0;
        hipGetDevice(&dev); hipDeviceGetAttribute(&cus, hipDeviceAttributeMultiprocessorCount, dev);
        if (hipFuncSetAttribute((const void*)hybrid_fwd, hipFuncAttributeMaxDynamicSharedMemorySize, LDS_BYTES + 16) != hipSuccess) { fprintf(stderr, "kernel_launch: hipFuncSetAttribute failed\n"); grid = -1; return; }
        hipOccupancyMaxActiveBlocksPerMultiprocessor(&per_cu, (const void*)hybrid_fwd, NTHR, LDS_BYTES + 16);
        if (per_cu < 1) { fprintf(stderr, "kernel_launch: occupancy query says %d blocks per CU\n", per_cu); per_cu = 1; }
        grid = cus * 1;
        fprintf(stderr, "kernel_launch: cus %d per_cu %d grid %d\n", cus, per_cu, grid);
    }
    if (grid < 0) return;
    hipMemsetAsync((char*)d_ws + WS_BAR, 0, 16384, stream);
    Params p{};
    for (int i = 0; i < 32; ++i) p.in[i] = (const float*)d_in[i];
    p.out = (float*)d_out; p.ws = (uchar*)d_ws;
#if MULTI_LAUNCH
    for (int ph = 0; ph < 31; ++ph) { p.ph_lo = ph; p.ph_hi = ph + 1; hipLaunchKernelGGL(hybrid_fwd, dim3(grid), dim3(NTHR), LDS_BYTES + 16, stream, p); }
#else
    p.ph_lo = 0; p.ph_hi = 31;
    void* args[] = {&p};
    hipError_t e = hipLaunchCooperativeKernel((const void*)hybrid_fwd, dim3(grid), dim3(NTHR), args, LDS_BYTES + 16, stream);
    if (e != hipSuccess) fprintf(stderr, "cooperative launch failed: %s (grid %d)\n", hipGetErrorString(e), grid);
#endif
}
```

Before: 6.928 ms.

## Split decode rows into split-K mini GEMM and use atomic work queue in mixer

The 1024 decode rows of the N=1024 GEMM phases (branch merge, out-proj, FFN down, PLE gate) are taken out of the 256-row tiled GEMM and handled by a new per-strip mini GEMM. It splits K across wave halves, reads operands directly from global memory, and reduces the halves through LDS. This is meant to cut the padding and tail imbalance of the last partial tile row. The mixer phase also replaces static strided item assignment with a dynamic atomic counter, and the SSD prompt conv loop batches four row loads ahead. The cost is a per-unit atomic plus two barriers, and mini GEMM loads that do not go through LDS.

```diff
diff --git a/kernel.hip b/kernel.hip
--- a/kernel.hip
+++ b/kernel.hip
@@ -110,88 +110,145 @@
     __device__ __forceinline__ const char* pb(const Unit& u) const { return (const char*)(Bt + u.lay * b_lay + (size_t)u.pn * BM * ldb + (size_t)u.seg * K); }
 };
 
+__device__ __forceinline__ void p3_rowscale(const GPh& P, const int row, const int seg, float& rs0, float& rs1) {
+    rs0 = 1.f; rs1 = 1.f;
+    if (seg < 2) { const f32x4 a0 = *(const f32x4*)(P.SSQ + (size_t)row * 16), a1 = *(const f32x4*)(P.SSQ + (size_t)row * 16 + 4), b0 = *(const f32x4*)(P.SSQ + (size_t)row * 16 + 8), b1 = *(const f32x4*)(P.SSQ + (size_t)row * 16 + 12);
+        rs0 = rsqrtf((a0[0] + a0[1] + a0[2] + a0[3] + a1[0] + a1[1] + a1[2] + a1[3]) * (1.0f / 512.0f) + EPS);
+        rs1 = rsqrtf((b0[0] + b0[1] + b0[2] + b0[3] + b1[0] + b1[1] + b1[2] + b1[3]) * (1.0f / 512.0f) + EPS); }
+}
+__device__ __forceinline__ void p3_elem(const GPh& P, f32x4& v, const int row, const int col, const int seg, const float rs0, const float rs1) {
+    const bf16_t* prow = P.PROJ + (size_t)row * NPROJ;
+    if (seg == 0) { v = v * (rs0 * frcp(rs1)); }
+    else if (seg == 1) { const u32x2 ga = *(const u32x2*)(prow + C_GA + col), gb = *(const u32x2*)(prow + C_GB + col);
+        v[0] *= rs1 * bf_lo(ga.x) * frcp(bf_lo(gb.x)); v[1] *= rs1 * bf_hi(ga.x) * frcp(bf_hi(gb.x)); v[2] *= rs1 * bf_lo(ga.y) * frcp(bf_lo(gb.y)); v[3] *= rs1 * bf_hi(ga.y) * frcp(bf_hi(gb.y)); }
+    else if (seg == 2) { const u32x2 ga = *(const u32x2*)(prow + C_GB + col), gb = *(const u32x2*)(prow + C_GC + col);
+        v[0] *= bf_lo(ga.x) * frcp(bf_lo(gb.x)); v[1] *= bf_hi(ga.x) * frcp(bf_hi(gb.x)); v[2] *= bf_lo(ga.y) * frcp(bf_lo(gb.y)); v[3] *= bf_hi(ga.y) * frcp(bf_hi(gb.y)); }
+    else { const u32x2 gc = *(const u32x2*)(prow + C_GC + col);
+        u32x2 o; o.x = cvt_pk_bf16(v[0] * bf_lo(gc.x), v[1] * bf_hi(gc.x)); o.y = cvt_pk_bf16(v[2] * bf_lo(gc.y), v[3] * bf_hi(gc.y)); *(u32x2*)(P.O + (size_t)row * 1024 + col) = o; }
+}
+template <int EPI>
+__device__ __forceinline__ void epi_row(const GPh& P, f32x4 (&a)[2][2], const int row, const int col0, const int pn, const int wc, const int fq, const int seg, const int lay) {
+    if constexpr (EPI == EPI_UP) {
+        bf16_t* O = P.O + (size_t)lay * MT * 1024;
+#pragma unroll
+        for (int bj = 0; bj < 2; ++bj)
+#pragma unroll
+            for (int n = 0; n < 2; ++n) { const int col = col0 + bj * HALF + n * 16; const f32x4 v = a[bj][n];
+                u32x2 o; o.x = cvt_pk_bf16(v[0], v[1]); o.y = cvt_pk_bf16(v[2], v[3]); *(u32x2*)(O + (size_t)row * 1024 + col) = o; }
+    } else if constexpr (EPI == EPI_P1) {
+        const float r = rownorm(P.rss, row);
+#pragma unroll
+        for (int bj = 0; bj < 2; ++bj)
+#pragma unroll
+            for (int n = 0; n < 2; ++n) { const int col = col0 + bj * HALF + n * 16; f32x4 v = a[bj][n] * r;
+                if (pn == 28) { if (col - NPROJ < 16) *(f32x4*)(P.DT + (size_t)row * 16 + (col - NPROJ)) = v; }
+                else {
+                    if (pn >= 10 && pn < 14) { v[0] = gelu_tanh(v[0]); v[1] = gelu_tanh(v[1]); v[2] = gelu_tanh(v[2]); v[3] = gelu_tanh(v[3]); }
+                    else if (pn >= 16) { v[0] = sigmoidf_(v[0]); v[1] = sigmoidf_(v[1]); v[2] = sigmoidf_(v[2]); v[3] = sigmoidf_(v[3]); }
+                    u32x2 o; o.x = cvt_pk_bf16(v[0], v[1]); o.y = cvt_pk_bf16(v[2], v[3]); *(u32x2*)(P.O + (size_t)row * NPROJ + col) = o; } }
+    } else if constexpr (EPI == EPI_P3) {
+        float rs0, rs1; p3_rowscale(P, row, seg, rs0, rs1);
+#pragma unroll
+        for (int bj = 0; bj < 2; ++bj)
+#pragma unroll
+            for (int n = 0; n < 2; ++n) p3_elem(P, a[bj][n], row, col0 + bj * HALF + n * 16, seg, rs0, rs1);
+    } else if constexpr (EPI == EPI_P5) {
+        const float r = rownorm(P.rss, row);
+#pragma unroll
+        for (int bj = 0; bj < 2; ++bj) { const f32x4 g = a[bj][0] * r, uu = a[bj][1] * r;
+            const int ocol = 16 * (8 * pn + 4 * bj + wc) + 4 * fq;
+            u32x2 o; o.x = cvt_pk_bf16(siluf_(g[0]) * uu[0], siluf_(g[1]) * uu[1]); o.y = cvt_pk_bf16(siluf_(g[2]) * uu[2], siluf_(g[3]) * uu[3]);
+            *(u32x2*)(P.O + (size_t)row * DFF + ocol) = o; }
+    } else {
+        float ss = 0.f; float r7 = 0.f;
+        if constexpr (EPI == EPI_P7) r7 = rownorm(P.rss, row);
+#pragma unroll
+        for (int bj = 0; bj < 2; ++bj)
+#pragma unroll
+            for (int n = 0; n < 2; ++n) { const int col = col0 + bj * HALF + n * 16; const f32x4 v = a[bj][n];
+                f32x4 xv = *(const f32x4*)(P.X + (size_t)row * 1024 + col);
+                if constexpr (EPI == EPI_P7) { const u32x2 up = *(const u32x2*)(P.UPB + (size_t)row * 1024 + col);
+                    xv[0] += bf_lo(up.x) * sigmoidf_(v[0] * r7); xv[1] += bf_hi(up.x) * sigmoidf_(v[1] * r7); xv[2] += bf_lo(up.y) * sigmoidf_(v[2] * r7); xv[3] += bf_hi(up.y) * sigmoidf_(v[3] * r7); }
+                else xv += v;
+                *(f32x4*)(P.X + (size_t)row * 1024 + col) = xv;
+                ss += xv[0] * xv[0] + xv[1] * xv[1] + xv[2] * xv[2] + xv[3] * xv[3];
+                const f32x4 gn = *(const f32x4*)(P.gnext + col);
+                u32x2 o; o.x = cvt_pk_bf16(xv[0] * gn[0], xv[1] * gn[1]); o.y = cvt_pk_bf16(xv[2] * gn[2], xv[3] * gn[3]); *(u32x2*)(P.XN + (size_t)row * 1024 + col) = o; }
+        ss += shx(ss, 16); ss += shx(ss, 32);
+        if (fq == 0) P.rss_next[(size_t)row * 16 + pn * 4 + wc] = ss;
+    }
+}
 template <int EPI>
 __device__ __forceinline__ void epilogue(const GPh& P, f32x4 (&acc)[2][2][4][2], const Unit& u, int, int, int, int) {
     const int tid_ = TIDX, wid_ = tid_ >> 6, wr = wid_ >> 2, wc = wid_ & 3, fr = tid_ & 15, fq = (tid_ >> 4) & 3;
     const int row0 = u.pm * BM + wr * 64 + fr, col0 = u.pn * BM + wc * 32 + 4 * fq;
-    if constexpr (EPI == EPI_UP) {
-        bf16_t* O = P.O + (size_t)u.lay * MT * 1024;
-#pragma unroll
-        for (int ai = 0; ai < 2; ++ai)
-#pragma unroll
-            for (int m = 0; m < 4; ++m) { const int row = row0 + ai * HALF + m * 16;
+#pragma unroll
+    for (int ai = 0; ai < 2; ++ai)
+#pragma unroll
+        for (int m = 0; m < 4; ++m) {
+            const int row = row0 + ai * HALF + m * 16;
+            if constexpr (EPI == EPI_P3) {
+                float rs0, rs1; p3_rowscale(P, row, u.seg, rs0, rs1);
 #pragma unroll
                 for (int bj = 0; bj < 2; ++bj)
 #pragma unroll
-                    for (int n = 0; n < 2; ++n) { const int col = col0 + bj * HALF + n * 16; const f32x4 v = acc[ai][bj][m][n];
-                        u32x2 o; o.x = cvt_pk_bf16(v[0], v[1]); o.y = cvt_pk_bf16(v[2], v[3]); *(u32x2*)(O + (size_t)row * 1024 + col) = o; } }
-    } else if constexpr (EPI == EPI_P1) {
-        const int pn = u.pn;
-#pragma unroll
-        for (int ai = 0; ai < 2; ++ai)
-#pragma unroll
-            for (int m = 0; m < 4; ++m) { const int row = row0 + ai * HALF + m * 16; const float r = rownorm(P.rss, row);
-#pragma unroll
-                for (int bj = 0; bj < 2; ++bj)
-#pragma unroll
-                    for (int n = 0; n < 2; ++n) { const int col = col0 + bj * HALF + n * 16; f32x4 v = acc[ai][bj][m][n] * r;
-                        if (pn == 28) { if (col - NPROJ < 16) *(f32x4*)(P.DT + (size_t)row * 16 + (col - NPROJ)) = v; }
-                        else {
-                            if (pn >= 10 && pn < 14) { v[0] = gelu_tanh(v[0]); v[1] = gelu_tanh(v[1]); v[2] = gelu_tanh(v[2]); v[3] = gelu_tanh(v[3]); }
-                            else if (pn >= 16) { v[0] = sigmoidf_(v[0]); v[1] = sigmoidf_(v[1]); v[2] = sigmoidf_(v[2]); v[3] = sigmoidf_(v[3]); }
-                            u32x2 o; o.x = cvt_pk_bf16(v[0], v[1]); o.y = cvt_pk_bf16(v[2], v[3]); *(u32x2*)(P.O + (size_t)row * NPROJ + col) = o; } } }
-    } else if constexpr (EPI == EPI_P3) {
-        const int seg = u.seg;
-#pragma unroll
-        for (int ai = 0; ai < 2; ++ai)
-#pragma unroll
-            for (int m = 0; m < 4; ++m) { const int row = row0 + ai * HALF + m * 16;
-                float rs0 = 1.f, rs1 = 1.f;
-                if (seg < 2) { const f32x4 a0 = *(const f32x4*)(P.SSQ + (size_t)row * 16), a1 = *(const f32x4*)(P.SSQ + (size_t)row * 16 + 4), b0 = *(const f32x4*)(P.SSQ + (size_t)row * 16 + 8), b1 = *(const f32x4*)(P.SSQ + (size_t)row * 16 + 12);
-                    rs0 = rsqrtf((a0[0] + a0[1] + a0[2] + a0[3] + a1[0] + a1[1] + a1[2] + a1[3]) * (1.0f / 512.0f) + EPS);
-                    rs1 = rsqrtf((b0[0] + b0[1] + b0[2] + b0[3] + b1[0] + b1[1] + b1[2] + b1[3]) * (1.0f / 512.0f) + EPS); }
-                const bf16_t* prow = P.PROJ + (size_t)row * NPROJ;
-#pragma unroll
-                for (int bj = 0; bj < 2; ++bj)
-#pragma unroll
-                    for (int n = 0; n < 2; ++n) { const int col = col0 + bj * HALF + n * 16; f32x4 v = acc[ai][bj][m][n];
-                        if (seg == 0) { v = v * (rs0 * frcp(rs1)); acc[ai][bj][m][n] = v; }
-                        else if (seg == 1) { const u32x2 ga = *(const u32x2*)(prow + C_GA + col), gb = *(const u32x2*)(prow + C_GB + col);
-                            v[0] *= rs1 * bf_lo(ga.x) * frcp(bf_lo(gb.x)); v[1] *= rs1 * bf_hi(ga.x) * frcp(bf_hi(gb.x)); v[2] *= rs1 * bf_lo(ga.y) * frcp(bf_lo(gb.y)); v[3] *= rs1 * bf_hi(ga.y) * frcp(bf_hi(gb.y)); acc[ai][bj][m][n] = v; }
-                        else if (seg == 2) { const u32x2 ga = *(const u32x2*)(prow + C_GB + col), gb = *(const u32x2*)(prow + C_GC + col);
-                            v[0] *= bf_lo(ga.x) * frcp(bf_lo(gb.x)); v[1] *= bf_hi(ga.x) * frcp(bf_hi(gb.x)); v[2] *= bf_lo(ga.y) * frcp(bf_lo(gb.y)); v[3] *= bf_hi(ga.y) * frcp(bf_hi(gb.y)); acc[ai][bj][m][n] = v; }
-                        else { const u32x2 gc = *(const u32x2*)(prow + C_GC + col);
-                            u32x2 o; o.x = cvt_pk_bf16(v[0] * bf_lo(gc.x), v[1] * bf_hi(gc.x)); o.y = cvt_pk_bf16(v[2] * bf_lo(gc.y), v[3] * bf_hi(gc.y)); *(u32x2*)(P.O + (size_t)row * 1024 + col) = o; } } }
-    } else if constexpr (EPI == EPI_P5) {
-#pragma unroll
-        for (int ai = 0; ai < 2; ++ai)
-#pragma unroll
-            for (int m = 0; m < 4; ++m) { const int row = row0 + ai * HALF + m * 16; const float r = rownorm(P.rss, row);
-#pragma unroll
-                for (int bj = 0; bj < 2; ++bj) { const f32x4 g = acc[ai][bj][m][0] * r, uu = acc[ai][bj][m][1] * r;
-                    const int ocol = 16 * (8 * u.pn + 4 * bj + wc) + 4 * fq;
-                    u32x2 o; o.x = cvt_pk_bf16(siluf_(g[0]) * uu[0], siluf_(g[1]) * uu[1]); o.y = cvt_pk_bf16(siluf_(g[2]) * uu[2], siluf_(g[3]) * uu[3]);
-                    *(u32x2*)(P.O + (size_t)row * DFF + ocol) = o; } }
-    } else {
-#pragma unroll
-        for (int ai = 0; ai < 2; ++ai)
-#pragma unroll
-            for (int m = 0; m < 4; ++m) { const int row = row0 + ai * HALF + m * 16; float ss = 0.f; float r7 = 0.f;
-                if constexpr (EPI == EPI_P7) r7 = rownorm(P.rss, row);
-#pragma unroll
-                for (int bj = 0; bj < 2; ++bj)
-#pragma unroll
-                    for (int n = 0; n < 2; ++n) { const int col = col0 + bj * HALF + n * 16; f32x4 v = acc[ai][bj][m][n];
-                        f32x4 xv = *(const f32x4*)(P.X + (size_t)row * 1024 + col);
-                        if constexpr (EPI == EPI_P7) { const u32x2 up = *(const u32x2*)(P.UPB + (size_t)row * 1024 + col);
-                            xv[0] += bf_lo(up.x) * sigmoidf_(v[0] * r7); xv[1] += bf_hi(up.x) * sigmoidf_(v[1] * r7); xv[2] += bf_lo(up.y) * sigmoidf_(v[2] * r7); xv[3] += bf_hi(up.y) * sigmoidf_(v[3] * r7); }
-                        else xv += v;
-                        *(f32x4*)(P.X + (size_t)row * 1024 + col) = xv;
-                        ss += xv[0] * xv[0] + xv[1] * xv[1] + xv[2] * xv[2] + xv[3] * xv[3];
-                        const f32x4 gn = *(const f32x4*)(P.gnext + col);
-                        u32x2 o; o.x = cvt_pk_bf16(xv[0] * gn[0], xv[1] * gn[1]); o.y = cvt_pk_bf16(xv[2] * gn[2], xv[3] * gn[3]); *(u32x2*)(P.XN + (size_t)row * 1024 + col) = o; }
-                ss += shx(ss, 16); ss += shx(ss, 32);
-                if (fq == 0) P.rss_next[(size_t)row * 16 + u.pn * 4 + wc] = ss; }
+                    for (int n = 0; n < 2; ++n) p3_elem(P, acc[ai][bj][m][n], row, col0 + bj * HALF + n * 16, u.seg, rs0, rs1);
+            } else {
+                f32x4 a[2][2] = {{acc[ai][0][m][0], acc[ai][0][m][1]}, {acc[ai][1][m][0], acc[ai][1][m][1]}};
+                epi_row<EPI>(P, a, row, col0, u.pn, wc, fq, u.seg, u.lay);
+            }
+        }
+}
+
+template <int EPI>
+__device__ __forceinline__ void mini_gemm(LAS uchar* lds, const GPh& P) {
+    const int tid = TIDX, wid = tid >> 6, lane = tid & 63, kh = wid >> 2, wc = wid & 3, fr = lane & 15, fq = lane >> 4;
+    const int nseg = P.nseg, K = P.K, Kh = K >> 1;
+    for (int su = P.c; su < 256; su += P.G) {
+        const int strip = su >> 2, pn = su & 3; const int row = MPR + strip * 16 + fr;
+        const bf16_t* Ap = P.A + (size_t)row * P.lda + fq * 8;
+        const bf16_t* Bp = P.Bt + (size_t)(pn * 256 + wc * 32 + fr) * P.ldb + fq * 8;
+        f32x4 a[2][2];
+#pragma unroll
+        for (int bj = 0; bj < 2; ++bj)
+#pragma unroll
+            for (int n = 0; n < 2; ++n) a[bj][n] = (f32x4){0.f, 0.f, 0.f, 0.f};
+        __syncthreads();
+        for (int seg = 0; seg < nseg; ++seg) {
+            const int kbeg = seg * K + kh * Kh;
+#pragma unroll 1
+            for (int k0 = kbeg; k0 < kbeg + Kh; k0 += 128) {
+                bf16x8 af[4], bfr[4][2][2];
+#pragma unroll
+                for (int s = 0; s < 4; ++s) { af[s] = *(const bf16x8*)(Ap + k0 + s * 32);
+#pragma unroll
+                    for (int bj = 0; bj < 2; ++bj)
+#pragma unroll
+                        for (int n = 0; n < 2; ++n) bfr[s][bj][n] = *(const bf16x8*)(Bp + (size_t)(bj * HALF + n * 16) * P.ldb + k0 + s * 32); }
+#pragma unroll
+                for (int s = 0; s < 4; ++s)
+#pragma unroll
+                    for (int bj = 0; bj < 2; ++bj)
+#pragma unroll
+                        for (int n = 0; n < 2; ++n) a[bj][n] = __builtin_amdgcn_mfma_f32_16x16x32_bf16(bfr[s][bj][n], af[s], a[bj][n], 0, 0, 0);
+            }
+            if (EPI == EPI_P3 && seg < 3) epi_row<EPI>(P, a, row, pn * 256 + wc * 32 + 4 * fq, pn, wc, fq, seg, 0);
+        }
+        LAS f32x4* xch = (LAS f32x4*)lds;
+        if (kh == 1) {
+#pragma unroll
+            for (int bj = 0; bj < 2; ++bj)
+#pragma unroll
+                for (int n = 0; n < 2; ++n) xch[((wc * 4 + bj * 2 + n) * 64) + lane] = a[bj][n];
+        }
+        __syncthreads();
+        if (kh == 0) {
+#pragma unroll
+            for (int bj = 0; bj < 2; ++bj)
+#pragma unroll
+                for (int n = 0; n < 2; ++n) a[bj][n] += xch[((wc * 4 + bj * 2 + n) * 64) + lane];
+            epi_row<EPI>(P, a, row, pn * 256 + wc * 32 + 4 * fq, pn, wc, fq, nseg - 1, 0);
+        }
     }
 }
 
@@ -325,7 +382,7 @@
             *(u32x4*)(dst + (size_t)map_row(n0 + n, map) * ldd + dcol0 + k0 + k8) = o; } }
 }
 
-__device__ void phase_pre(LAS uchar* lds, const Params& P) {
+__device__ __forceinline__ void phase_pre(LAS uchar* lds, const Params& P) {
     const int tid = TIDX, G = GDIM, bid = BIDX;
     uchar* ws = (P.ws + launder_z());
     LAS float* T = (LAS float*)lds;
@@ -393,7 +450,7 @@
 constexpr int L_CS = 0, L_BS = 34816, L_BDT = 69632, L_XT = 104448, L_SB = 121856, L_SC = 139264;
 __device__ __forceinline__ int xbc_chan(int cc, int h, int g) { return cc < 64 ? h * 64 + cc : (cc < 192 ? 1024 + g * 128 + (cc - 64) : 1280 + g * 128 + (cc - 192)); }
 
-__device__ void ssd_prompt(LAS uchar* lds, const Params& P, int l, int b, int h) {
+__device__ __forceinline__ void ssd_prompt(LAS uchar* lds, const Params& P, int l, int b, int h) {
     const int tid = TIDX, lane = tid & 63, w = tid >> 6, fr = lane & 15, fq = lane >> 4, g = h >> 3;
     const bf16_t* PROJ = (const bf16_t*)((P.ws + launder_z()) + WS_PROJ); const float* DT = (const float*)((P.ws + launder_z()) + WS_DT);
     bf16_t* Y = (bf16_t*)((P.ws + launder_z()) + WS_Y); float* SSQ = (float*)((P.ws + launder_z()) + WS_SSQ);
@@ -431,9 +488,14 @@
                 u32x4 v = (u32x4){0u, 0u, 0u, 0u}; if (pos >= 0) v = *(const u32x4*)(PROJ + (size_t)(b * 2048 + pos) * NPROJ + C_XBC + ch);
                 hx[k][0] = bf_lo(v.x); hx[k][1] = bf_hi(v.x); hx[k][2] = bf_lo(v.y); hx[k][3] = bf_hi(v.y); hx[k][4] = bf_lo(v.z); hx[k][5] = bf_hi(v.z); hx[k][6] = bf_lo(v.w); hx[k][7] = bf_hi(v.w); }
 #pragma unroll 1
-            for (int t2 = 0; t2 < 8; ++t2) {
-                const int lr = lr0 + 2 * t2;
-                const u32x4 v0 = *(const u32x4*)(PROJ + (size_t)(grow0 + lr) * NPROJ + C_XBC + ch), v1 = *(const u32x4*)(PROJ + (size_t)(grow0 + lr + 1) * NPROJ + C_XBC + ch);
+            for (int hh = 0; hh < 4; ++hh) {
+            u32x4 rv[4];
+#pragma unroll
+            for (int k = 0; k < 4; ++k) rv[k] = *(const u32x4*)(PROJ + (size_t)(grow0 + lr0 + 4 * hh + k) * NPROJ + C_XBC + ch);
+#pragma unroll
+            for (int t2 = 0; t2 < 2; ++t2) {
+                const int lr = lr0 + 4 * hh + 2 * t2;
+                const u32x4 v0 = rv[2 * t2], v1 = rv[2 * t2 + 1];
                 float x0[8], x1[8], o0[8], o1[8];
                 x0[0] = bf_lo(v0.x); x0[1] = bf_hi(v0.x); x0[2] = bf_lo(v0.y); x0[3] = bf_hi(v0.y); x0[4] = bf_lo(v0.z); x0[5] = bf_hi(v0.z); x0[6] = bf_lo(v0.w); x0[7] = bf_hi(v0.w);
                 x1[0] = bf_lo(v1.x); x1[1] = bf_hi(v1.x); x1[2] = bf_lo(v1.y); x1[3] = bf_hi(v1.y); x1[4] = bf_lo(v1.z); x1[5] = bf_hi(v1.z); x1[6] = bf_lo(v1.w); x1[7] = bf_hi(v1.w);
@@ -457,6 +519,7 @@
                     q.x = cvt_pk_bf16(o1[0], o1[1]); q.y = cvt_pk_bf16(o1[2], o1[3]); q.z = cvt_pk_bf16(o1[4], o1[5]); q.w = cvt_pk_bf16(o1[6], o1[7]); *(LAS u32x4*)(lds + L_CS + (lr + 1) * PB + n0 * 2) = q;
                 }
             }
+            }
         }
         __syncthreads();
         {
@@ -511,7 +574,7 @@
     }
 }
 
-__device__ void ssd_sample(LAS uchar* lds, const Params& P, int l, int b, int hp) {
+__device__ __forceinline__ void ssd_sample(LAS uchar* lds, const Params& P, int l, int b, int hp) {
     const int tid = TIDX, half = tid >> 8, t8 = tid & 255, h = hp * 2 + half, g = h >> 3;
     const bf16_t* PROJ = (const bf16_t*)((P.ws + launder_z()) + WS_PROJ); const float* DT = (const float*)((P.ws + launder_z()) + WS_DT);
     bf16_t* Y = (bf16_t*)((P.ws + launder_z()) + WS_Y); float* SSQ = (float*)((P.ws + launder_z()) + WS_SSQ);
@@ -569,7 +632,7 @@
     }
 }
 
-__device__ void sgu_prompt(LAS uchar* lds, const Params& P, int l, int b, int c, int g) {
+__device__ __forceinline__ void sgu_prompt(LAS uchar* lds, const Params& P, int l, int b, int c, int g) {
     const int tid = TIDX, lane = tid & 63, w = tid >> 6, fr = lane & 15, fq = lane >> 4;
     const bf16_t* PROJ = (const bf16_t*)((P.ws + launder_z()) + WS_PROJ); bf16_t* Y = (bf16_t*)((P.ws + launder_z()) + WS_Y);
     LAS float* smu = (LAS float*)(lds + 69632); LAS float* srs = smu + 128;
@@ -621,7 +684,7 @@
     }
 }
 
-__device__ void sgu_sample(LAS uchar* lds, const Params& P, int l, int b) {
+__device__ __forceinline__ void sgu_sample(LAS uchar* lds, const Params& P, int l, int b) {
     const int tid = TIDX, lane = tid & 63, w = tid >> 6, ch = tid, g = ch >> 7;
     const bf16_t* PROJ = (const bf16_t*)((P.ws + launder_z()) + WS_PROJ); bf16_t* Y = (bf16_t*)((P.ws + launder_z()) + WS_Y);
     LAS float* red = (LAS float*)lds;
@@ -653,7 +716,7 @@
         Y[(size_t)(row0 + t) * 2048 + 1024 + ch] = (bf16_t)(cvt_pk_bf16(u[t] * o, 0.f) & 0xffffu); }
 }
 
-__device__ void pool_prompt(const Params& P, int tile) {
+__device__ __forceinline__ void pool_prompt(const Params& P, int tile) {
     const int tid = TIDX, cgp = tid & 63, rsg = tid >> 6, ch0 = cgp * 8, wdw = 2 << (cgp >> 4);
     const bf16_t* PROJ = (const bf16_t*)((P.ws + launder_z()) + WS_PROJ); bf16_t* Y = (bf16_t*)((P.ws + launder_z()) + WS_Y);
     const int b = tile >> 4, pos0 = (tile & 15) * 128 + rsg * 16; const size_t rbase = (size_t)b * 2048;
@@ -675,7 +738,7 @@
         if (po >= 0) { const u32x4 q = *(const u32x4*)(PROJ + (rbase + po) * NPROJ + C_POOL + ch0);
             S[0] -= bf_lo(q.x); S[1] -= bf_hi(q.x); S[2] -= bf_lo(q.y); S[3] -= bf_hi(q.y); S[4] -= bf_lo(q.z); S[5] -= bf_hi(q.z); S[6] -= bf_lo(q.w); S[7] -= bf_hi(q.w); } }
 }
-__device__ void pool_sample(const Params& P, int l, int si) {
+__device__ __forceinline__ void pool_sample(const Params& P, int l, int si) {
     const int tid = TIDX, cgp = tid & 63, ch0 = cgp * 8, wdw = 2 << (cgp >> 4), b = si * 8 + (tid >> 6);
     const bf16_t* PROJ = (const bf16_t*)((P.ws + launder_z()) + WS_PROJ); bf16_t* Y = (bf16_t*)((P.ws + launder_z()) + WS_Y);
     const float* buf = PIN(I_SPOOL) + (size_t)(l * 128 + b) * 15 * 512 + ch0;
@@ -701,7 +764,7 @@
             S[0] -= a[0]; S[1] -= a[1]; S[2] -= a[2]; S[3] -= a[3]; S[4] -= c[0]; S[5] -= c[1]; S[6] -= c[2]; S[7] -= c[3]; } }
 }
 constexpr int NC_CP = 8 * 3 * 1536, NC_CS = 128 * 3 * 1536, NC_PP = 8 * 15 * 512, NC_PS = 128 * 15 * 512, NC_ALL = NC_CP + NC_CS + NC_PP + NC_PS;
-__device__ void state_copy(const Params& P, int l, int item) {
+__device__ __forceinline__ void state_copy(const Params& P, int l, int item) {
     const bf16_t* PROJ = (const bf16_t*)((P.ws + launder_z()) + WS_PROJ);
     for (int j = 0; j < 16; ++j) { int e = item * 8192 + j * NTHR + TIDX; if (e >= NC_ALL) return;
         if (e < NC_CP) { const int ch = e % 1536, k = (e / 1536) % 3, b = e / 4608; (P.out + launder_z())[O_CONVP + (size_t)l * NC_CP + e] = bf1(PROJ[(size_t)(b * 2048 + 2045 + k) * NPROJ + C_XBC + ch]); continue; } e -= NC_CP;
@@ -712,16 +775,20 @@
     }
 }
 
-__device__ void phase_mixer(LAS uchar* lds, const Params& P, int l) {
+__device__ __forceinline__ void phase_mixer(LAS uchar* lds, const Params& P, int l) {
     const int G = GDIM, bid = BIDX;
     constexpr int N_B = 1024, N_C = 512, N_D = 128, N_E = 128, N_E2 = 16, N_F = (NC_ALL + 8191) / 8192;
     constexpr int N_REST = N_B + N_C + N_D + N_E + N_E2 + N_F;
-    int start, step;
-    if (G > 128) { if (bid < 128) { ssd_prompt(lds, P, l, bid >> 4, bid & 15); start = -1; step = 1; } else { start = bid - 128; step = G - 128; } }
-    else { for (int i = bid; i < 128; i += G) ssd_prompt(lds, P, l, i >> 4, i & 15); start = bid; step = G; }
-    if (start < 0) return;
-    for (int it = start; it < N_REST; it += step) {
-        int j = it;
+    if (G > 128) { if (bid < 128) ssd_prompt(lds, P, l, bid >> 4, bid & 15); }
+    else { for (int i = bid; i < 128; i += G) ssd_prompt(lds, P, l, i >> 4, i & 15); }
+    unsigned* ctr = (unsigned*)((P.ws + launder_z()) + WS_BAR) + 3584 + 64 * l;
+    volatile LAS unsigned* bc = (volatile LAS unsigned*)(lds + LDS_BYTES) + 2;
+    for (;;) {
+        __syncthreads();
+        if (TIDX == 0) bc[0] = __hip_atomic_fetch_add(ctr, 1u, __ATOMIC_RELAXED, __HIP_MEMORY_SCOPE_AGENT);
+        __syncthreads();
+        int j = (int)bc[0];
+        if (j >= N_REST) break;
         if (j < N_C) { sgu_prompt(lds, P, l, j >> 6, (j >> 2) & 15, j & 3); continue; } j -= N_C;
         if (j < N_B) { ssd_sample(lds, P, l, j >> 3, j & 7); continue; } j -= N_B;
         if (j < N_D) { sgu_sample(lds, P, l, j); continue; } j -= N_D;
@@ -817,16 +884,16 @@
     case 0: { GINIT g.Bt = (const bf16_t*)(ws + WS_WIN) + (size_t)l * NIN * 1024; g.nN = NIN / 256;
         g.rss = RSS + (size_t)(3 * l) * MT * 16; g.O = (bf16_t*)(ws + WS_PROJ); gemm_phase<EPI_P1>(lds, g); } break;
     case 2: { GINIT g.A = (const bf16_t*)(ws + WS_Y); g.Bt = (const bf16_t*)(ws + WS_WBR) + (size_t)l * 1024 * 2048; g.lda = 2048; g.ldb = 2048; g.K = 512; g.nseg = 4;
-        g.O = (bf16_t*)(ws + WS_MRG); gemm_phase<EPI_P3>(lds, g); } break;
+        g.O = (bf16_t*)(ws + WS_MRG); g.nM = 64; gemm_phase<EPI_P3>(lds, g); mini_gemm<EPI_P3>(lds, g); } break;
     case 3: { GINIT g.A = (const bf16_t*)(ws + WS_MRG); g.Bt = (const bf16_t*)(ws + WS_WOUT) + (size_t)l * 1024 * 1024;
-        g.rss_next = RSS + (size_t)(3 * l + 1) * MT * 16; g.gnext = PIN(I_NFFN) + (size_t)l * 1024; gemm_phase<EPI_P4>(lds, g); } break;
+        g.rss_next = RSS + (size_t)(3 * l + 1) * MT * 16; g.gnext = PIN(I_NFFN) + (size_t)l * 1024; g.nM = 64; gemm_phase<EPI_P4>(lds, g); mini_gemm<EPI_P4>(lds, g); } break;
     case 4: { GINIT g.A = xn_alt; g.Bt = (const bf16_t*)(ws + WS_WGU) + (size_t)l * 5632 * 1024; g.nN = 22;
         g.rss = RSS + (size_t)(3 * l + 1) * MT * 16; g.O = (bf16_t*)(ws + WS_ACT); gemm_phase<EPI_P5>(lds, g); } break;
     case 5: { GINIT g.A = (const bf16_t*)(ws + WS_ACT); g.Bt = (const bf16_t*)(ws + WS_WDN) + (size_t)l * 1024 * DFF; g.lda = DFF; g.ldb = DFF; g.K = DFF;
-        g.XN = xn_cur; g.rss_next = RSS + (size_t)(3 * l + 2) * MT * 16; g.gnext = PIN(I_NPLE) + (size_t)l * 1024; gemm_phase<EPI_P6>(lds, g); } break;
+        g.XN = xn_cur; g.rss_next = RSS + (size_t)(3 * l + 2) * MT * 16; g.gnext = PIN(I_NPLE) + (size_t)l * 1024; g.nM = 64; gemm_phase<EPI_P6>(lds, g); mini_gemm<EPI_P6>(lds, g); } break;
     default: { GINIT g.Bt = (const bf16_t*)(ws + WS_WPG) + (size_t)l * 1024 * 1024;
         g.rss = RSS + (size_t)(3 * l + 2) * MT * 16; g.rss_next = RSS + (size_t)(3 * l + 3) * MT * 16; g.gnext = l < 3 ? PIN(I_NMIX) + (size_t)(l + 1) * 1024 : PIN(I_FN);
-        g.UPB = (const bf16_t*)(ws + WS_UP) + (size_t)l * MT * 1024; gemm_phase<EPI_P7>(lds, g); } break;
+        g.UPB = (const bf16_t*)(ws + WS_UP) + (size_t)l * MT * 1024; g.nM = 64; gemm_phase<EPI_P7>(lds, g); mini_gemm<EPI_P7>(lds, g); } break;
     }
 #undef GINIT
 }
```

New measurement: 6.321 ms. -8.8%, faster.
